# Optimization experiments

Hardware: AMD Instinct MI355X
Metric: run time of the kernel (lower is better)

The kernel has to match this reference:

```python
"""Hybrid autoregressive decoder trunk: DEPTH post-norm (DeepNorm) layers. Each layer is ONE adaLN-conditioned mixer sub-layer with four parallel head groups (Hymba-style) reading the same modulated input through one combined input projection:
  A  short gated convolution (LFM2 style)            512 ch  (4 heads x 128)
  B  dilated sliding-window attention (LongNet mix)  512 ch  (8 heads x 64), T5 relative bias
  C  RG-LRU (Griffin/Hawk) after width-4 causal conv 512 ch  (8 block-diagonal heads x 64)
  D  S5 diagonal complex SSM + GLU                   512 ch  (32 groups x 16 ch, 64-dim state each)
Each branch output is multiplied by its own SiLU gate path, the four are concatenated and mapped by one output projection.
x <- LayerNorm(alpha * x + (1 + gate_c) * W_out(concat(branches))).
Inputs: x (BATCH, SEQ, D_MODEL), c (BATCH, D_MODEL), per-layer parameters stacked on a leading DEPTH axis, rel_bias (32, 8) shared by all layers.
Output: (BATCH, SEQ, D_MODEL).
"""
import math
import jax, jax.numpy as jnp
from jax import lax

D_MODEL = 2048
BATCH = 1
SEQ = 8192
DEPTH = 2

D_MIX = D_MODEL
BR = D_MIX // 4
CONV_A_WIDTH = 3
ATT_HEADS = 8
ATT_HEAD_DIM = BR // ATT_HEADS
DILATIONS = ((128, 1), (512, 4), (2048, 16))
BLK = 128
REL_BUCKETS = 32
REL_MAX_DIST = 2048
LRU_HEADS = 8
LRU_HEAD_DIM = BR // LRU_HEADS
CONV_C_WIDTH = 4
LRU_C = 8.0
S5_CH = 16
S5_GROUPS = BR // S5_CH
S5_STATE = 64
N_IN = 4 * BR + 4 * BR + 2 * BR + 2 * BR
ALPHA = (2 * DEPTH) ** 0.25
BETA = (8 * DEPTH) ** -0.25
LN_EPS = 1e-5


def layer_norm(x, g, b):
    xf = x.astype(jnp.float32)
    mu = jnp.mean(xf, axis=-1, keepdims=True)
    var = jnp.mean(jnp.square(xf - mu), axis=-1, keepdims=True)
    return ((xf - mu) * lax.rsqrt(var + LN_EPS)).astype(x.dtype) * g + b


def causal_dwconv(x, w):
    """Depthwise causal conv over positions. x (B,S,C), w (K,C); w[K-1] hits the current position."""
    K = w.shape[0]
    S = x.shape[1]
    xp = jnp.pad(x, ((0, 0), (K - 1, 0), (0, 0)))
    y = xp[:, :S] * w[0]
    for j in range(1, K):
        y = y + xp[:, j:j + S] * w[j]
    return y


def t5_bucket(dist):
    """Causal T5 relative-position bucket for non-negative int distances."""
    max_exact = REL_BUCKETS // 2
    nf = jnp.maximum(dist, 1).astype(jnp.float32)
    large = max_exact + (jnp.log(nf / max_exact) / math.log(REL_MAX_DIST / max_exact)
                         * (REL_BUCKETS - max_exact)).astype(jnp.int32)
    large = jnp.minimum(large, REL_BUCKETS - 1)
    return jnp.where(dist < max_exact, dist, large)


def dilated_group(q, k, v, rel_bias, window, dil):
    """One (window, dilation) pattern: query t attends to t, t-d, ..., t-window.
    Positions are gathered by stride into d residue subsequences; on each, a banded causal
    window of span = window//d is evaluated with 128-query blocks against [previous, current] key blocks.
    q,k,v (B,S,H,hd) -> o (B,S,H,hd), lse (B,S,H) float32."""
    Bsz, S, H, hd = q.shape
    span = window // dil
    assert span <= BLK
    unit = dil * BLK
    S_pad = -(-S // unit) * unit
    nb = S_pad // unit
    pad = ((0, 0), (0, S_pad - S), (0, 0), (0, 0))

    def split(t):
        return jnp.pad(t, pad).reshape(Bsz, nb, BLK, dil, H, hd)

    def with_prev(t):
        prev = jnp.pad(t, ((0, 0), (1, 0), (0, 0), (0, 0), (0, 0), (0, 0)))[:, :-1]
        return jnp.concatenate([prev, t], axis=2)

    qb = split(q)
    kk = with_prev(split(k))
    vv = with_prev(split(v))
    s = jnp.einsum('bnirhd,bnjrhd->bnrhij', qb, kk).astype(jnp.float32)

    i = jnp.arange(BLK)[:, None]
    j = jnp.arange(2 * BLK)[None, :]
    delta = i + BLK - j
    bucket = t5_bucket(jnp.clip(delta, 0, span) * dil)
    bias = jnp.transpose(rel_bias[bucket], (2, 0, 1)).astype(jnp.float32)
    valid = (delta >= 0) & (delta <= span)
    has_prev = (jnp.arange(nb)[:, None, None] > 0) | (j >= BLK)[None]
    mask = valid[None] & has_prev

    s = jnp.where(mask[None, :, None, None], s + bias, -1e30)
    m = jnp.max(s, axis=-1, keepdims=True)
    p = jnp.exp(s - m)
    l = jnp.sum(p, axis=-1, keepdims=True)
    o = jnp.einsum('bnrhij,bnjrhd->bnirhd', (p / l).astype(v.dtype), vv)
    lse = (m + jnp.log(l))[..., 0]
    lse = jnp.transpose(lse, (0, 1, 4, 2, 3)).reshape(Bsz, S_pad, H)[:, :S]
    o = o.reshape(Bsz, S_pad, H, hd)[:, :S]
    return o, lse


def dilated_attention(q, k, v, rel_bias):
    """LongNet mixture: combine the dilation patterns weighted by their softmax denominators."""
    outs, lses = [], []
    for window, dil in DILATIONS:
        o, lse = dilated_group(q, k, v, rel_bias, window, dil)
        outs.append(o)
        lses.append(lse)
    w = jax.nn.softmax(jnp.stack(lses, axis=0), axis=0)
    return jnp.einsum('gbsh,gbshd->bshd', w.astype(q.dtype), jnp.stack(outs, axis=0))


def linear_combine(e1, e2):
    a1, b1 = e1
    a2, b2 = e2
    return a1 * a2, a2 * b1 + b2


def complex_combine(e1, e2):
    ar1, ai1, br1, bi1 = e1
    ar2, ai2, br2, bi2 = e2
    return (ar2 * ar1 - ai2 * ai1,
            ar2 * ai1 + ai2 * ar1,
            ar2 * br1 - ai2 * bi1 + br2,
            ar2 * bi1 + ai2 * br1 + bi2)


def rglru_branch(xb, conv_w, conv_b, wa, ba, wx, bx, lam):
    """Griffin recurrent branch: causal conv4 -> RG-LRU. xb (B,S,BR)."""
    Bsz, S, _ = xb.shape
    xc = causal_dwconv(xb, conv_w) + conv_b
    xh = xc.reshape(Bsz, S, LRU_HEADS, LRU_HEAD_DIM)
    r = jax.nn.sigmoid(jnp.einsum('bshi,hij->bshj', xh, wa).reshape(Bsz, S, BR) + ba)
    ig = jax.nn.sigmoid(jnp.einsum('bshi,hij->bshj', xh, wx).reshape(Bsz, S, BR) + bx)
    log_a = -LRU_C * r * jax.nn.softplus(-lam)
    a = jnp.exp(log_a)
    mult = jnp.sqrt(-jnp.expm1(2.0 * log_a))
    _, h = lax.associative_scan(linear_combine, (a, mult * ig * xc), axis=1)
    return h


def s5_branch(u, lam_re, lam_im, log_dt, b_re, b_im, c_re, c_im, d_skip, w_glu, b_glu):
    """S5: per channel group of 16, a 64-dim complex diagonal state (ZOH), y = Re(C x) + D u, GELU, GLU."""
    Bsz, S, _ = u.shape
    ug = u.reshape(Bsz, S, S5_GROUPS, S5_CH)
    dt = jnp.exp(log_dt)[:, None]
    mag = jnp.exp(lam_re * dt)
    ab_re = mag * jnp.cos(lam_im * dt)
    ab_im = mag * jnp.sin(lam_im * dt)
    den = lam_re * lam_re + lam_im * lam_im
    f_re = ((ab_re - 1.0) * lam_re + ab_im * lam_im) / den
    f_im = (ab_im * lam_re - (ab_re - 1.0) * lam_im) / den
    bb_re = f_re[..., None] * b_re - f_im[..., None] * b_im
    bb_im = f_re[..., None] * b_im + f_im[..., None] * b_re
    bu_re = jnp.einsum('bsgc,gpc->bsgp', ug, bb_re)
    bu_im = jnp.einsum('bsgc,gpc->bsgp', ug, bb_im)
    a_re = jnp.broadcast_to(ab_re, bu_re.shape)
    a_im = jnp.broadcast_to(ab_im, bu_im.shape)
    _, _, x_re, x_im = lax.associative_scan(complex_combine, (a_re, a_im, bu_re, bu_im), axis=1)
    y = jnp.einsum('gcp,bsgp->bsgc', c_re, x_re) - jnp.einsum('gcp,bsgp->bsgc', c_im, x_im)
    y = y.reshape(Bsz, S, BR) + d_skip * u
    y = jax.nn.gelu(y)
    return y * jax.nn.sigmoid(y @ w_glu + b_glu)


def setup_inputs(seed: int = 0) -> dict:
    key = jax.random.key(seed)
    ks = jax.random.split(key, 32)

    def nrm(k, shape, scale):
        return scale * jax.random.normal(k, shape, jnp.float32)

    HD = LRU_HEAD_DIM
    a_c = jax.random.uniform(ks[13], (DEPTH, BR), jnp.float32, minval=0.9, maxval=0.999)
    a0 = a_c ** (1.0 / LRU_C)
    lru_lambda = jnp.log(a0) - jnp.log1p(-a0)
    n_idx = jnp.arange(S5_STATE, dtype=jnp.float32)
    return {
        "x": nrm(ks[0], (BATCH, SEQ, D_MODEL), 1.0),
        "c": nrm(ks[1], (BATCH, D_MODEL), 1.0),
        "rel_bias": nrm(ks[2], (REL_BUCKETS, ATT_HEADS), 0.5),
        "w_ada": nrm(ks[3], (DEPTH, D_MODEL, 3 * D_MODEL), 0.1 * D_MODEL ** -0.5),
        "b_ada": nrm(ks[4], (DEPTH, 3 * D_MODEL), 0.01),
        "w_in": nrm(ks[5], (DEPTH, D_MODEL, N_IN), D_MODEL ** -0.5),
        "conv_a": nrm(ks[6], (DEPTH, CONV_A_WIDTH, BR), CONV_A_WIDTH ** -0.5),
        "conv_c": nrm(ks[7], (DEPTH, CONV_C_WIDTH, BR), CONV_C_WIDTH ** -0.5),
        "conv_c_b": nrm(ks[8], (DEPTH, BR), 0.01),
        "lru_wa": nrm(ks[9], (DEPTH, LRU_HEADS, HD, HD), HD ** -0.5),
        "lru_ba": nrm(ks[10], (DEPTH, BR), 0.01),
        "lru_wx": nrm(ks[11], (DEPTH, LRU_HEADS, HD, HD), HD ** -0.5),
        "lru_bx": nrm(ks[12], (DEPTH, BR), 0.01),
        "lru_lambda": lru_lambda,
        "s5_lam_re": -0.5 + nrm(ks[14], (DEPTH, S5_GROUPS, S5_STATE), 0.01),
        "s5_lam_im": jnp.pi * n_idx + nrm(ks[15], (DEPTH, S5_GROUPS, S5_STATE), 0.01),
        "s5_log_dt": jax.random.uniform(ks[16], (DEPTH, S5_GROUPS), jnp.float32,
                                        minval=math.log(1e-3), maxval=math.log(1e-1)),
        "s5_b_re": nrm(ks[17], (DEPTH, S5_GROUPS, S5_STATE, S5_CH), (2 * S5_CH) ** -0.5),
        "s5_b_im": nrm(ks[18], (DEPTH, S5_GROUPS, S5_STATE, S5_CH), (2 * S5_CH) ** -0.5),
        "s5_c_re": nrm(ks[19], (DEPTH, S5_GROUPS, S5_CH, S5_STATE), (2 * S5_STATE) ** -0.5),
        "s5_c_im": nrm(ks[20], (DEPTH, S5_GROUPS, S5_CH, S5_STATE), (2 * S5_STATE) ** -0.5),
        "s5_d": nrm(ks[21], (DEPTH, BR), 1.0),
        "s5_w_glu": nrm(ks[22], (DEPTH, BR, BR), BR ** -0.5),
        "s5_b_glu": nrm(ks[23], (DEPTH, BR), 0.01),
        "w_out": nrm(ks[24], (DEPTH, D_MIX, D_MODEL), BETA * D_MIX ** -0.5),
        "ln_g": 1.0 + nrm(ks[25], (DEPTH, D_MODEL), 0.01),
        "ln_b": nrm(ks[26], (DEPTH, D_MODEL), 0.01),
    }


def reference(x, c, rel_bias, w_ada, b_ada, w_in, conv_a, conv_c, conv_c_b, lru_wa, lru_ba,
              lru_wx, lru_bx, lru_lambda, s5_lam_re, s5_lam_im, s5_log_dt, s5_b_re, s5_b_im,
              s5_c_re, s5_c_im, s5_d, s5_w_glu, s5_b_glu, w_out, ln_g, ln_b):
    Bsz, S, _ = x.shape
    cond = jax.nn.silu(c)
    for l in range(DEPTH):
        ada = cond @ w_ada[l] + b_ada[l]
        shift, scale, gate = jnp.split(ada, 3, axis=-1)
        h = x * (1.0 + scale[:, None]) + shift[:, None]
        proj = h @ w_in[l]
        pa, pb, pc, pd = jnp.split(proj, [4 * BR, 8 * BR, 10 * BR], axis=-1)

        a_b, a_c, a_x, a_g = jnp.split(pa, 4, axis=-1)
        y_a = a_b * causal_dwconv(a_c * a_x, conv_a[l]) * jax.nn.silu(a_g)

        q, k, v, b_g = jnp.split(pb, 4, axis=-1)
        q = q.reshape(Bsz, S, ATT_HEADS, ATT_HEAD_DIM) * (ATT_HEAD_DIM ** -0.5)
        k = k.reshape(Bsz, S, ATT_HEADS, ATT_HEAD_DIM)
        v = v.reshape(Bsz, S, ATT_HEADS, ATT_HEAD_DIM)
        y_b = dilated_attention(q, k, v, rel_bias).reshape(Bsz, S, BR) * jax.nn.silu(b_g)

        c_x, c_g = jnp.split(pc, 2, axis=-1)
        y_c = rglru_branch(c_x, conv_c[l], conv_c_b[l], lru_wa[l], lru_ba[l], lru_wx[l],
                           lru_bx[l], lru_lambda[l]) * jax.nn.silu(c_g)

        d_u, d_g = jnp.split(pd, 2, axis=-1)
        y_d = s5_branch(d_u, s5_lam_re[l], s5_lam_im[l], s5_log_dt[l], s5_b_re[l], s5_b_im[l],
                        s5_c_re[l], s5_c_im[l], s5_d[l], s5_w_glu[l], s5_b_glu[l]) * jax.nn.silu(d_g)

        y = jnp.concatenate([y_a, y_b, y_c, y_d], axis=-1) @ w_out[l]
        x = layer_norm(ALPHA * x + (1.0 + gate[:, None]) * y, ln_g[l], ln_b[l])
    return x
```

## Files before the change

kernel.hip:

```cpp
#include <hip/hip_runtime.h>
#include <cstdio>
#include <cstdint>
namespace pg8 {
#define PG8_LAS __attribute__((address_space(3)))
typedef unsigned short bf16_t;
typedef short bf16x8 __attribute__((ext_vector_type(8)));
typedef float f32x4 __attribute__((ext_vector_type(4)));
typedef unsigned u32x4 __attribute__((ext_vector_type(4)));
constexpr int BM = 256, BK = 64, HALF = 128, HTB = HALF * BK * 2  , STAGE_BYTES = 8 * HTB, NXCD = 8, WGM = 8;

__host__ __device__ __forceinline__ int lds_byte(int r, int c) { const int st = (r >> 4) * 2 + (c >> 5), rr = r & 15, cc = c & 31, ob = rr * 64 + cc * 2; return st * 1024 + (ob ^ (((ob >> 9) & 1) << 5)); }
__host__ __device__ __forceinline__ void stage_rc(int b, int& R, int& C) { const int st = b / 1024, sb = b % 1024, swz = sb ^ (((sb >> 9) & 1) << 5); R = (st >> 1) * 16 + swz / 64; C = (st & 1) * 32 + (swz % 64) / 2; }
__host__ __device__ __forceinline__ int perm32(int rho) { const int n = rho >> 4, i = rho & 15; return 8 * (i >> 2) + 4 * n + (i & 3); }

struct Unit { int pm, pn; };
struct Gemm { const bf16_t* A; const bf16_t* Bt; int M, N, K; };

struct StaticOrder {
    int nM, nN, nwg, G, c;
    __host__ __device__ void init(int M, int N, int G_, int c_) { nM = M / BM; nN = N / BM; nwg = nM * nN; G = G_; c = c_; }
    __host__ __device__ bool next(int i, Unit& u) const {
        const long L = (long)i * G + c; if (L >= nwg) return false;
        int wgid = (int)L; { const int q = nwg / NXCD, r = nwg % NXCD, xcd = wgid % NXCD, off = wgid / NXCD; wgid = (xcd < r ? xcd * (q + 1) : r * (q + 1) + (xcd - r) * q) + off; }
        const int nig = WGM * nN, gid = wgid / nig, fm = gid * WGM, gsz = (nM - fm) < WGM ? (nM - fm) : WGM;
        u.pm = fm + ((wgid % nig) % gsz); u.pn = (wgid % nig) / gsz; return true;
    }
    __device__ __forceinline__ void a_ready(const Unit&) const {}
    __device__ __forceinline__ void done(const Unit&) const {}
};

__device__ __forceinline__ unsigned cvt_pk_bf16(float lo, float hi) { unsigned r; asm volatile("v_cvt_pk_bf16_f32 %0, %1, %2" : "=v"(r) : "v"(lo), "v"(hi)); return r; }
typedef float f32x2 __attribute__((ext_vector_type(2)));

__device__ __forceinline__ float silu_f(float v) { return v * __builtin_amdgcn_rcpf(1.0f + __expf(-v)); }
__device__ __forceinline__ float sigm_f(float v) { return __builtin_amdgcn_rcpf(1.0f + __expf(-v)); }
__device__ __forceinline__ float bflo(unsigned w) { return __uint_as_float(w << 16); }
__device__ __forceinline__ float bfhi(unsigned w) { return __uint_as_float(w & 0xffff0000u); }

struct EpiProj {
    static constexpr bool PERM = true, AFTER_DRAIN = false;
    bf16_t* O; int ldc;
    __device__ __forceinline__ void operator()(const f32x4 (&acc)[2][2][4][2], const Unit& u, int wr, int wc, int fr, int fq) const {
        const int row0 = u.pm * BM + wr * 64 + fr, col0 = u.pn * BM + wc * 32 + 8 * fq;
        const int pn = u.pn; const bool gate = (pn == 6) | (pn == 7) | (pn == 14) | (pn == 15) | (pn == 18) | (pn == 19) | (pn == 22) | (pn == 23);
#pragma unroll
        for (int ai = 0; ai < 2; ++ai)
#pragma unroll
            for (int m = 0; m < 4; ++m) { bf16_t* rowp = O + (size_t)(row0 + ai * HALF + m * 16) * ldc + col0;
#pragma unroll
                for (int bj = 0; bj < 2; ++bj) { f32x4 v0 = acc[ai][bj][m][0], v1 = acc[ai][bj][m][1];
                    if (gate) {
#pragma unroll
                        for (int j = 0; j < 4; ++j) { v0[j] = silu_f(v0[j]); v1[j] = silu_f(v1[j]); } }
                    u32x4 w; w.x = cvt_pk_bf16(v0[0], v0[1]); w.y = cvt_pk_bf16(v0[2], v0[3]); w.z = cvt_pk_bf16(v1[0], v1[1]); w.w = cvt_pk_bf16(v1[2], v1[3]);
                    *(u32x4*)(rowp + bj * HALF) = w; } }
    }
};
struct EpiGlu {
    static constexpr bool PERM = true, AFTER_DRAIN = false;
    bf16_t* O; int ldo; const bf16_t* Y; int ldy; const bf16_t* G; int ldg; const float* bias;
    __device__ __forceinline__ void operator()(const f32x4 (&acc)[2][2][4][2], const Unit& u, int wr, int wc, int fr, int fq) const {
        const int row0 = u.pm * BM + wr * 64 + fr, col0 = u.pn * BM + wc * 32 + 8 * fq;
        f32x4 bv[2][2];
#pragma unroll
        for (int bj = 0; bj < 2; ++bj)
#pragma unroll
            for (int n = 0; n < 2; ++n) bv[bj][n] = *(const f32x4*)(bias + col0 + bj * HALF + 4 * n);
#pragma unroll
        for (int ai = 0; ai < 2; ++ai)
#pragma unroll
            for (int m = 0; m < 4; ++m) { const size_t row = (size_t)(row0 + ai * HALF + m * 16);
#pragma unroll
                for (int bj = 0; bj < 2; ++bj) { const int col = col0 + bj * HALF;
                    const u32x4 yv = *(const u32x4*)(Y + row * ldy + col), gv = *(const u32x4*)(G + row * ldg + col);
                    const f32x4 v0 = acc[ai][bj][m][0] + bv[bj][0], v1 = acc[ai][bj][m][1] + bv[bj][1];
                    u32x4 w;
                    w.x = cvt_pk_bf16(bflo(yv.x) * sigm_f(v0[0]) * bflo(gv.x), bfhi(yv.x) * sigm_f(v0[1]) * bfhi(gv.x));
                    w.y = cvt_pk_bf16(bflo(yv.y) * sigm_f(v0[2]) * bflo(gv.y), bfhi(yv.y) * sigm_f(v0[3]) * bfhi(gv.y));
                    w.z = cvt_pk_bf16(bflo(yv.z) * sigm_f(v1[0]) * bflo(gv.z), bfhi(yv.z) * sigm_f(v1[1]) * bfhi(gv.z));
                    w.w = cvt_pk_bf16(bflo(yv.w) * sigm_f(v1[2]) * bflo(gv.w), bfhi(yv.w) * sigm_f(v1[3]) * bfhi(gv.w));
                    *(u32x4*)(O + row * ldo + col) = w; } }
    }
};
struct EpiRes {
    static constexpr bool PERM = false, AFTER_DRAIN = false;
    const float* X; float* Z; int ldc; const float* gate; float alpha;
    __device__ __forceinline__ void operator()(const f32x4 (&acc)[2][2][4][2], const Unit& u, int wr, int wc, int fr, int fq) const {
        const int row0 = u.pm * BM + wr * 64 + fr, col0 = u.pn * BM + wc * 32 + 4 * fq;
        f32x4 gv[2][2];
#pragma unroll
        for (int bj = 0; bj < 2; ++bj)
#pragma unroll
            for (int n = 0; n < 2; ++n) gv[bj][n] = *(const f32x4*)(gate + col0 + bj * HALF + n * 16) + 1.0f;
#pragma unroll
        for (int ai = 0; ai < 2; ++ai)
#pragma unroll
            for (int m = 0; m < 4; ++m) { const size_t off = (size_t)(row0 + ai * HALF + m * 16) * ldc + col0;
#pragma unroll
                for (int bj = 0; bj < 2; ++bj)
#pragma unroll
                    for (int n = 0; n < 2; ++n) { const f32x4 xv = *(const f32x4*)(X + off + bj * HALF + n * 16);
                        *(f32x4*)(Z + off + bj * HALF + n * 16) = xv * alpha + gv[bj][n] * acc[ai][bj][m][n]; } }
    }
};

template <class Epi, class Sched, bool ALIGN_EPI = false, bool SP2 = false>
__device__ __forceinline__ void gemm_phase(PG8_LAS unsigned char* lds, const Gemm g, const Sched& S, const Epi& E) {
    int tid_ = threadIdx.x; asm volatile("" : "+v"(tid_));
    const int tid = tid_, wid = __builtin_amdgcn_readfirstlane(tid >> 6), lane = tid & 63, wr = wid >> 2, wc = wid & 3, fr = lane & 15, fq = lane >> 4;
    const int K = g.K, nt = K / BK;
    unsigned voffA[2], voffB[2];
#pragma unroll
    for (int i = 0; i < 2; ++i) { int R, C; stage_rc(tid * 16 + i * 8192, R, C); const int Rb = Epi::PERM ? ((R & ~31) + perm32(R & 31)) : R;
        voffA[i] = (unsigned)(R * K + C) * 2u; voffB[i] = (unsigned)(Rb * K + C) * 2u; }
    const size_t kstep = (size_t)(BK * 2);
    const size_t hstep = (size_t)HALF * K * 2;
    const size_t tstep = 2 * hstep;
    const unsigned ldsw = (unsigned)wid * 1024u;
    const int aoff = lds_byte(wr * 64 + fr, fq * 8), boff = lds_byte(wc * 32 + fr, fq * 8);
#define PG8_SA(b, h) (((b) * 2 + (h)) * HTB)
#define PG8_SB(b, h) ((4 + (b) * 2 + (h)) * HTB)
#define PG8_STAGE(bufoff, gbase, voff) do { _Pragma("unroll") for (int _i = 0; _i < 2; ++_i) \
        __builtin_amdgcn_global_load_lds((const unsigned*)((const char*)(gbase) + (voff)[_i]), (PG8_LAS unsigned*)(lds + (bufoff) + ldsw + _i * 8192), 16, 0, 0); } while (0)
#define PG8_LDA(dst, b, h) do { _Pragma("unroll") for (int m = 0; m < 4; ++m) _Pragma("unroll") for (int k = 0; k < 2; ++k) dst[m][k] = *(const PG8_LAS bf16x8*)(lds + PG8_SA(b, h) + aoff + m * 2048 + k * 1024); } while (0)
#define PG8_LDB(dst, b, h) do { _Pragma("unroll") for (int n = 0; n < 2; ++n) _Pragma("unroll") for (int k = 0; k < 2; ++k) dst[n][k] = *(const PG8_LAS bf16x8*)(lds + PG8_SB(b, h) + boff + n * 2048 + k * 1024); } while (0)
#define PG8_MMA(ai, bj, At, Bt) do { __builtin_amdgcn_s_setprio(1); _Pragma("unroll") for (int m = 0; m < 4; ++m) _Pragma("unroll") for (int n = 0; n < 2; ++n) _Pragma("unroll") for (int k = 0; k < 2; ++k) \
        acc[ai][bj][m][n] = __builtin_amdgcn_mfma_f32_16x16x32_bf16(Bt[n][k], At[m][k], acc[ai][bj][m][n], 0, 0, 0); __builtin_amdgcn_s_setprio(0); } while (0)
#define PG8_WAIT_V(n) asm volatile("s_waitcnt vmcnt(" #n ")" ::: "memory")
#define PG8_WAIT_L(n) asm volatile("s_waitcnt lgkmcnt(" #n ")" ::: "memory")
#define PG8_BAR __builtin_amdgcn_s_barrier()
#define PG8_SCHED __builtin_amdgcn_sched_barrier(0)
    Unit cur, nxt; int ui = 0;
    if (!S.next(0, cur)) return;
    f32x4 acc[2][2][4][2];
#pragma unroll
    for (int a = 0; a < 2; ++a)
#pragma unroll
        for (int b = 0; b < 2; ++b)
#pragma unroll
            for (int m = 0; m < 4; ++m)
#pragma unroll
                for (int n = 0; n < 2; ++n) acc[a][b][m][n] = (f32x4){0.f, 0.f, 0.f, 0.f};
    bf16x8 At[4][2], B0[2][2], B1[2][2];
    const char* cA = (const char*)g.A + (size_t)cur.pm * tstep; const char* cB = (const char*)g.Bt + (size_t)cur.pn * tstep;
    S.a_ready(cur);
    if constexpr (SP2) {
        PG8_STAGE(PG8_SB(0, 0), cB, voffB); PG8_STAGE(PG8_SB(0, 1), cB + hstep, voffB); PG8_STAGE(PG8_SA(0, 0), cA, voffA); PG8_STAGE(PG8_SA(0, 1), cA + hstep, voffA);
        if (wr == 1) PG8_BAR;
        PG8_WAIT_V(2); PG8_BAR;
        PG8_STAGE(PG8_SB(1, 0), cB + kstep, voffB); PG8_STAGE(PG8_SA(1, 0), cA + kstep, voffA); PG8_STAGE(PG8_SB(1, 1), cB + hstep + kstep, voffB);
        PG8_WAIT_V(6); PG8_BAR;
    } else {
        PG8_STAGE(PG8_SB(0, 0), cB, voffB); PG8_STAGE(PG8_SA(0, 0), cA, voffA); PG8_STAGE(PG8_SB(0, 1), cB + hstep, voffB); PG8_STAGE(PG8_SA(0, 1), cA + hstep, voffA);
        if (wr == 1) PG8_BAR;
        PG8_WAIT_V(4); PG8_BAR;
        PG8_STAGE(PG8_SB(1, 0), cB + kstep, voffB); PG8_STAGE(PG8_SA(1, 0), cA + kstep, voffA); PG8_STAGE(PG8_SB(1, 1), cB + hstep + kstep, voffB);
        PG8_WAIT_V(6); PG8_BAR;
    }
    for (;;) {
        const bool has_next = S.next(ui + 1, nxt);
        const char* nA = has_next ? (const char*)g.A + (size_t)nxt.pm * tstep : cA; const char* nB = has_next ? (const char*)g.Bt + (size_t)nxt.pn * tstep : cB;
        for (int t = 0; t < nt; t += 2) {
            const bool last = (t == nt - 2);
            const char* a1 = cA + (size_t)(t + 1) * kstep;
            const char* a2 = last ? nA : cA + (size_t)(t + 2) * kstep; const char* b2 = last ? nB : cB + (size_t)(t + 2) * kstep;
            const char* a3 = a2 + kstep; const char* b3 = b2 + kstep;
            if (last && has_next) S.a_ready(nxt);
            if constexpr (SP2) {
            PG8_LDB(B0, 0, 0); PG8_LDB(B1, 0, 1); PG8_SCHED; PG8_LDA(At, 0, 0); PG8_STAGE(PG8_SA(1, 1), a1 + hstep, voffA);
            PG8_WAIT_V(8); PG8_WAIT_L(0); PG8_BAR; PG8_MMA(0, 0, At, B0); PG8_MMA(0, 1, At, B1); PG8_BAR; PG8_SCHED;
            PG8_LDA(At, 0, 1); PG8_STAGE(PG8_SB(0, 0), b2, voffB); PG8_STAGE(PG8_SB(0, 1), b2 + hstep, voffB); PG8_STAGE(PG8_SA(0, 0), a2, voffA);
            PG8_WAIT_V(8); PG8_WAIT_L(0); PG8_BAR; PG8_MMA(1, 0, At, B0); PG8_MMA(1, 1, At, B1); PG8_BAR; PG8_SCHED;
            PG8_LDB(B0, 1, 0); PG8_LDB(B1, 1, 1); PG8_SCHED; PG8_LDA(At, 1, 0); PG8_STAGE(PG8_SA(0, 1), a2 + hstep, voffA);
            PG8_WAIT_V(8); PG8_WAIT_L(0); PG8_BAR; PG8_MMA(0, 0, At, B0); PG8_MMA(0, 1, At, B1); PG8_BAR; PG8_SCHED;
            PG8_LDA(At, 1, 1); PG8_STAGE(PG8_SB(1, 0), b3, voffB); PG8_STAGE(PG8_SB(1, 1), b3 + hstep, voffB); PG8_STAGE(PG8_SA(1, 0), a3, voffA);
            PG8_WAIT_V(8); PG8_WAIT_L(0); PG8_BAR; PG8_MMA(1, 0, At, B0); PG8_MMA(1, 1, At, B1); PG8_BAR; PG8_SCHED;
            } else {
            PG8_LDB(B0, 0, 0); PG8_SCHED; PG8_LDA(At, 0, 0); PG8_STAGE(PG8_SA(1, 1), a1 + hstep, voffA);
            PG8_WAIT_L(8); PG8_BAR; PG8_WAIT_L(0); PG8_MMA(0, 0, At, B0); PG8_BAR; PG8_SCHED;
            PG8_LDB(B1, 0, 1); PG8_STAGE(PG8_SB(0, 0), b2, voffB);
            PG8_BAR; PG8_WAIT_L(0); PG8_MMA(0, 1, At, B1); PG8_BAR;
            PG8_LDA(At, 0, 1); PG8_STAGE(PG8_SA(0, 0), a2, voffA);
            PG8_BAR; PG8_WAIT_L(0); PG8_MMA(1, 0, At, B0); PG8_BAR; PG8_SCHED;
            PG8_STAGE(PG8_SB(0, 1), b2 + hstep, voffB);
            PG8_WAIT_V(6); PG8_BAR; PG8_MMA(1, 1, At, B1); PG8_BAR;
            PG8_LDB(B0, 1, 0); PG8_SCHED; PG8_LDA(At, 1, 0); PG8_STAGE(PG8_SA(0, 1), a2 + hstep, voffA);
            PG8_WAIT_L(8); PG8_BAR; PG8_WAIT_L(0); PG8_MMA(0, 0, At, B0); PG8_BAR; PG8_SCHED;
            PG8_LDB(B1, 1, 1); PG8_STAGE(PG8_SB(1, 0), b3, voffB);
            PG8_BAR; PG8_WAIT_L(0); PG8_MMA(0, 1, At, B1); PG8_BAR;
            PG8_LDA(At, 1, 1); PG8_STAGE(PG8_SA(1, 0), a3, voffA);
            PG8_BAR; PG8_WAIT_L(0); PG8_MMA(1, 0, At, B0); PG8_BAR; PG8_SCHED;
            PG8_STAGE(PG8_SB(1, 1), b3 + hstep, voffB);
            PG8_WAIT_V(6); PG8_BAR; PG8_MMA(1, 1, At, B1); PG8_BAR;
            }
        }
        if constexpr (ALIGN_EPI) { if (wr == 0) PG8_BAR; }
        if constexpr (!Epi::AFTER_DRAIN) { E(acc, cur, wr, wc, fr, fq); S.done(cur); }
        if (!has_next) break;
#pragma unroll
        for (int a = 0; a < 2; ++a)
#pragma unroll
            for (int b = 0; b < 2; ++b)
#pragma unroll
                for (int m = 0; m < 4; ++m)
#pragma unroll
                    for (int n = 0; n < 2; ++n) acc[a][b][m][n] = (f32x4){0.f, 0.f, 0.f, 0.f};
        cur = nxt; cA = nA; cB = nB; ++ui;
        if constexpr (ALIGN_EPI) { if (wr == 1) PG8_BAR; }
    }
    PG8_WAIT_V(0);
    if constexpr (!ALIGN_EPI) { if (wr == 0) PG8_BAR; }
    PG8_BAR;
    if constexpr (Epi::AFTER_DRAIN) { E.fused(acc, cur, wr, wc, fr, fq, lds, wid, lane); S.done(cur); }
#undef PG8_SA
#undef PG8_SB
#undef PG8_STAGE
#undef PG8_LDA
#undef PG8_LDB
#undef PG8_MMA
#undef PG8_WAIT_V
#undef PG8_WAIT_L
#undef PG8_BAR
#undef PG8_SCHED
}
}

#ifndef MK_FUSED
#define MK_FUSED 1
#endif
#define GAS __attribute__((address_space(1)))
#define LAS __attribute__((address_space(3)))
typedef unsigned short bf16;
typedef unsigned v4u __attribute__((ext_vector_type(4)));
typedef unsigned v2u __attribute__((ext_vector_type(2)));
typedef float f32x4 __attribute__((ext_vector_type(4)));
typedef float f32x2 __attribute__((ext_vector_type(2)));
typedef float f32x16 __attribute__((ext_vector_type(16)));
typedef short bf16x8 __attribute__((ext_vector_type(8)));
typedef short s16x4 __attribute__((ext_vector_type(4)));
typedef GAS unsigned gu32;

constexpr int NWAVES = 8, NTHR = 512;
constexpr int SEQ = 8192, DM = 2048, NIN = 6144, BR = 512, DEPTH = 2;
constexpr int COL_AB = 0, COL_AC = 512, COL_AX = 1024, COL_AG = 1536, COL_Q = 2048, COL_K = 2560, COL_V = 3072, COL_BG = 3584, COL_CX = 4096, COL_CG = 4608, COL_DU = 5120, COL_DG = 5632;
constexpr float LN_EPS = 1e-5f;
constexpr float ALPHA = 1.41421356237309515f;
constexpr int LRU_LC = 64, LRU_NC = SEQ / LRU_LC;
constexpr int S5_LC = 128, S5_NC = SEQ / S5_LC;
constexpr int ADA_KC = 32;
constexpr size_t MiB = 1u << 20;
constexpr size_t WS_CTL = 0, CTL_ZERO_BYTES = 65536;
constexpr size_t WS_WIN = 2 * MiB;
constexpr size_t WS_WOUT = 50 * MiB;
constexpr size_t WS_WGLU = 66 * MiB;
constexpr size_t WS_LRUW = 67 * MiB;
constexpr size_t WS_S5P = 68 * MiB;
constexpr size_t S5P_LAM1 = 0, S5P_LAML = 16384, S5P_BBT = 65536, S5P_CMT = 262144, S5P_SP8 = 524288, S5P_STRIDE = MiB;
constexpr size_t WS_ADAP = 70 * MiB;
constexpr size_t WS_ADAF = 72 * MiB;
constexpr size_t WS_H = 74 * MiB;
constexpr size_t WS_PROJ = 106 * MiB;
constexpr size_t WS_OG = 202 * MiB;
constexpr size_t WS_LSE = 226 * MiB;
constexpr size_t WS_YG = 227 * MiB;
constexpr size_t WS_LRUC = 235 * MiB;
constexpr size_t WS_S5C = 236 * MiB;
constexpr size_t WS_END = 237 * MiB;
constexpr int CW_BAR = 1024;
constexpr int RING_BYTES = 131072, LDSCTL_OFF = RING_BYTES, MISC_OFF = LDSCTL_OFF + 320, LDS_BYTES = 147456;

#define RLX_AGENT __ATOMIC_RELAXED, __HIP_MEMORY_SCOPE_AGENT
#define LDS_WAIT() asm volatile("s_waitcnt lgkmcnt(0)" ::: "memory")
__device__ __forceinline__ unsigned f2bf(float f) { unsigned u = __builtin_bit_cast(unsigned, f); return (u + 0x7fffu + ((u >> 16) & 1u)) >> 16; }
__device__ __forceinline__ unsigned pk2(float lo, float hi) { return f2bf(lo) | (f2bf(hi) << 16); }
__device__ __forceinline__ float bf2f(unsigned short b) { return __uint_as_float(((unsigned)b) << 16); }
__device__ __forceinline__ float bflo(unsigned w) { return __uint_as_float(w << 16); }
__device__ __forceinline__ float bfhi(unsigned w) { return __uint_as_float(w & 0xffff0000u); }
__device__ __forceinline__ float sigm(float v) { return __builtin_amdgcn_rcpf(1.0f + __expf(-v)); }

#define XB_TMO      128
#define XB_XCNT(j)  (256  + 64 * (j))
#define XB_XSUB(j)  (1280 + 64 * (j))
#define XB_XGEN(j)  (2304 + 64 * (j))
#define XB_TOP      3328
#define XB_TOPGEN   3392
#define XCD_BAR_WORDS 3456
#define XB_SPIN_CAP (1u << 22)
__device__ __forceinline__ unsigned xb_ld(unsigned* p)              { return __hip_atomic_load(p, __ATOMIC_RELAXED, __HIP_MEMORY_SCOPE_AGENT); }
__device__ __forceinline__ unsigned xb_add(unsigned* p, unsigned v) { return __hip_atomic_fetch_add(p, v, __ATOMIC_RELAXED, __HIP_MEMORY_SCOPE_AGENT); }
__device__ __forceinline__ unsigned xb_xcc_id() { return (unsigned)__builtin_amdgcn_s_getreg((3 << 11) | 20) & 0xFu; }
#define XB_SPIN(cond, bar) do { unsigned _sp = 0; while (cond) { __builtin_amdgcn_s_sleep(1); \
    if ((++_sp & 255u) == 0u) { if (xb_ld(&(bar)[XB_TMO])) break; if (_sp > XB_SPIN_CAP) { atomicAdd(&(bar)[XB_TMO], 1u); break; } } } } while (0)
struct XcdBarrier { unsigned* bar; unsigned x; volatile LAS unsigned* st; };
__device__ __forceinline__ XcdBarrier xcd_barrier_post(unsigned* bar, volatile LAS unsigned* st) {
    XcdBarrier b; b.bar = bar; b.x = xb_xcc_id(); b.st = st;
    if (threadIdx.x == 0) (void)xb_add(&bar[XB_XCNT(b.x)], 1u);
    return b;
}
__device__ __forceinline__ void xcd_barrier_complete(unsigned* bar, unsigned x, unsigned& nloc, unsigned& nx) {
    const unsigned G = gridDim.x * gridDim.y * gridDim.z;
    unsigned sum, cnt, mine, sp = 0u;
    for (;;) {
        sum = 0u; cnt = 0u; mine = 0u;
#pragma unroll
        for (unsigned j = 0; j < 16; ++j) { const unsigned c = xb_ld(&bar[XB_XCNT(j)]); sum += c; cnt += (c > 0u) ? 1u : 0u; mine = (j == x) ? c : mine; }
        if (sum == G) break;
        __builtin_amdgcn_s_sleep(1);
        if ((++sp & 255u) == 0u) { if (xb_ld(&bar[XB_TMO])) break; if (sp > XB_SPIN_CAP) { atomicAdd(&bar[XB_TMO], 1u); break; } }
    }
    nloc = mine > 0u ? mine : 1u; nx = cnt > 0u ? cnt : 1u;
}
__device__ __forceinline__ void xcd_barrier(const XcdBarrier& b) {
    asm volatile("s_waitcnt vmcnt(0)" ::: "memory");
    __syncthreads();
    if (threadIdx.x == 0) {
        unsigned* bar = b.bar;
        __builtin_amdgcn_s_waitcnt(0);
        unsigned nloc = b.st[0], nx = b.st[1];
        if (nloc == 0u) { xcd_barrier_complete(bar, b.x, nloc, nx); b.st[0] = nloc; b.st[1] = nx; }
        const unsigned old = xb_add(&bar[XB_XSUB(b.x)], 1u);
        const unsigned gen = old / nloc;
        if (old + 1u == (gen + 1u) * nloc) {
            __builtin_amdgcn_fence(__ATOMIC_RELEASE, "agent");
            asm volatile("s_waitcnt vmcnt(0)" ::: "memory");
            const unsigned og = xb_add(&bar[XB_TOP], 1u);
            const unsigned tg = og / nx;
            if (og + 1u == (tg + 1u) * nx) xb_add(&bar[XB_TOPGEN], 1u);
            else XB_SPIN(xb_ld(&bar[XB_TOPGEN]) == tg, bar);
            __builtin_amdgcn_fence(__ATOMIC_ACQUIRE, "agent");
            xb_add(&bar[XB_XGEN(b.x)], 1u);
            asm volatile("s_waitcnt vmcnt(0)" ::: "memory");
        } else {
            XB_SPIN(xb_ld(&bar[XB_XGEN(b.x)]) == gen, bar);
            __builtin_amdgcn_fence(__ATOMIC_ACQUIRE, "agent");
            asm volatile("s_waitcnt vmcnt(0)" ::: "memory");
        }
    }
    __syncthreads();
}

struct Params { const float* in[27]; float* out; unsigned char* ws; int ph_lo, ph_hi; };
enum { I_X = 0, I_C, I_RELB, I_WADA, I_BADA, I_WIN, I_CONVA, I_CONVC, I_CONVCB, I_LRUWA, I_LRUBA, I_LRUWX, I_LRUBX, I_LRULAM, I_S5LRE, I_S5LIM, I_S5LDT, I_S5BRE, I_S5BIM,
       I_S5CRE, I_S5CIM, I_S5D, I_S5WGLU, I_S5BGLU, I_WOUT, I_LNG, I_LNB };

__device__ __forceinline__ void p0_ada_item(const float* c, const float* w_ada, float* adaP, int item, int lane) {
    const int kc = item & (ADA_KC - 1), rest = item >> 5, cb = rest % 24, l = rest / 24;
    const float* W = w_ada + (size_t)l * DM * NIN + (size_t)(kc * 64) * NIN + cb * 256 + lane * 4;
    f32x4 acc = (f32x4){0.f, 0.f, 0.f, 0.f};
#pragma unroll 8
    for (int k = 0; k < 64; ++k) { const float cv = c[kc * 64 + k]; const float s = cv / (1.0f + expf(-cv)); const f32x4 w = *(const f32x4*)(W + (size_t)k * NIN); acc += w * s; }
    *(f32x4*)(adaP + ((size_t)(kc * 2 + l)) * NIN + cb * 256 + lane * 4) = acc;
}
__device__ __forceinline__ void p0_transpose_item(const float* W, int K, int N, bf16* WT, int row_off, LAS float* scr, int item, int lane) {
    const int nblk = N / 32, kb = item / nblk, nb = item % nblk, k0 = 64 * kb, n0 = 32 * nb;
#pragma unroll 8
    for (int i = 0; i < 32; ++i) { const int kk = 2 * i + (lane >> 5); scr[kk * 33 + (lane & 31)] = W[(size_t)(k0 + kk) * N + n0 + (lane & 31)]; }
    LDS_WAIT(); asm volatile("" ::: "memory");
    const int c = lane & 7;
#pragma unroll
    for (int j = 0; j < 4; ++j) { const int n = (lane >> 3) + 8 * j; const LAS float* s = scr + (8 * c) * 33 + n;
        v4u o; o.x = pk2(s[0 * 33], s[1 * 33]); o.y = pk2(s[2 * 33], s[3 * 33]); o.z = pk2(s[4 * 33], s[5 * 33]); o.w = pk2(s[6 * 33], s[7 * 33]);
        *(GAS v4u*)(WT + (size_t)(row_off + n0 + n) * K + k0 + 8 * c) = o; }
    LDS_WAIT(); asm volatile("" ::: "memory");
}
__device__ __forceinline__ void p0_s5_param(const Params& p, int idx) {
    const int l = idx >> 11, g = (idx >> 6) & 31, pp = idx & 63, lg = l * 32 + g;
    unsigned char* base = p.ws + WS_S5P + (size_t)l * S5P_STRIDE;
    const double dt = exp((double)p.in[I_S5LDT][lg]);
    const double lr = (double)p.in[I_S5LRE][lg * 64 + pp], li = (double)p.in[I_S5LIM][lg * 64 + pp];
    const double mag = exp(lr * dt), th = li * dt; const double ar = mag * cos(th), ai = mag * sin(th);
    const double den = lr * lr + li * li; const double fr = ((ar - 1.0) * lr + ai * li) / den, fi = (ai * lr - (ar - 1.0) * li) / den;
    ((f32x2*)(base + S5P_LAM1))[g * 64 + pp] = (f32x2){(float)ar, (float)ai};
    const double magL = exp(lr * dt * (double)S5_LC), thL = th * (double)S5_LC;
    ((f32x2*)(base + S5P_LAML))[g * 64 + pp] = (f32x2){(float)(magL * cos(thL)), (float)(magL * sin(thL))};
    bf16* bbT = (bf16*)(base + S5P_BBT) + (size_t)g * 128 * 16; bf16* cmT = (bf16*)(base + S5P_CMT) + (size_t)g * 16 * 128;
    const float* bre = p.in[I_S5BRE] + ((size_t)lg * 64 + pp) * 16; const float* bim = p.in[I_S5BIM] + ((size_t)lg * 64 + pp) * 16;
    for (int c = 0; c < 16; ++c) { const double br = bre[c], bi = bim[c];
        bbT[pp * 16 + c] = (bf16)f2bf((float)(fr * br - fi * bi)); bbT[(64 + pp) * 16 + c] = (bf16)f2bf((float)(fr * bi + fi * br)); }
    const float* cre = p.in[I_S5CRE] + (size_t)lg * 16 * 64; const float* cim = p.in[I_S5CIM] + (size_t)lg * 16 * 64;
    for (int c = 0; c < 16; ++c) { cmT[c * 128 + 2 * pp] = (bf16)f2bf(cre[c * 64 + pp]); cmT[c * 128 + 2 * pp + 1] = (bf16)f2bf(-cim[c * 64 + pp]); }
}
__device__ __forceinline__ void phase_p0(const Params& p, LAS unsigned char* lds, int gw, int NGW, int wave, int lane) {
    float* adaP = (float*)(p.ws + WS_ADAP);
    for (int it = gw; it < 2 * 24 * ADA_KC; it += NGW) p0_ada_item(p.in[I_C], p.in[I_WADA], adaP, it, lane);
    LAS float* scr = (LAS float*)(lds + wave * 16384);
    constexpr int I_IN = (DM / 64) * (NIN / 32), I_OUT = (DM / 64) * (DM / 32), I_GLU = (BR / 64) * (BR / 32), I_LRU = 2;
    constexpr int NITEMS = 2 * I_IN + 2 * I_OUT + 2 * I_GLU + 2 * 8 * 2 * I_LRU;
    for (int it = gw; it < NITEMS; it += NGW) {
        int r = it;
        if (r < 2 * I_IN) { const int l = r / I_IN; p0_transpose_item(p.in[I_WIN] + (size_t)l * DM * NIN, DM, NIN, (bf16*)(p.ws + WS_WIN) + (size_t)l * NIN * DM, 0, scr, r % I_IN, lane); continue; } r -= 2 * I_IN;
        if (r < 2 * I_OUT) { const int l = r / I_OUT; p0_transpose_item(p.in[I_WOUT] + (size_t)l * DM * DM, DM, DM, (bf16*)(p.ws + WS_WOUT) + (size_t)l * DM * DM, 0, scr, r % I_OUT, lane); continue; } r -= 2 * I_OUT;
        if (r < 2 * I_GLU) { const int l = r / I_GLU; p0_transpose_item(p.in[I_S5WGLU] + (size_t)l * BR * BR, BR, BR, (bf16*)(p.ws + WS_WGLU) + (size_t)l * BR * BR, 0, scr, r % I_GLU, lane); continue; } r -= 2 * I_GLU;
        { const int item = r & 1, mat = (r >> 1) & 1, lh = r >> 2;
          p0_transpose_item(p.in[mat ? I_LRUWX : I_LRUWA] + (size_t)lh * 64 * 64, 64, 64, (bf16*)(p.ws + WS_LRUW) + (size_t)lh * 128 * 64, mat * 64, scr, item, lane); }
    }
    const int gt = gw * 64 + lane, NGT = NGW * 64;
    for (int i = gt; i < 2 * 32 * 64; i += NGT) p0_s5_param(p, i);
    for (int i = gt; i < 2 * BR; i += NGT) { const int l = i / BR, ch = i % BR; const double lam = (double)p.in[I_LRULAM][i];
        ((float*)(p.ws + WS_S5P + (size_t)l * S5P_STRIDE + S5P_SP8))[ch] = (float)(8.0 * log1p(exp(-lam))); }
}

__device__ __forceinline__ void phase_p1(const Params& p, LAS unsigned char* lds, int bid, int G, int gw, int NGW, int tid, int lane) {
    const float* adaP = (const float*)(p.ws + WS_ADAP); float* adaF = (float*)(p.ws + WS_ADAF);
    LAS float* sv = (LAS float*)lds;
    for (int n = tid; n < 2 * DM; n += NTHR) { float s = p.in[I_BADA][n];
        for (int kc = 0; kc < ADA_KC; ++kc) s += adaP[(size_t)(kc * 2 + 0) * NIN + n];
        sv[n] = (n >= DM) ? 1.0f + s : s; }
    for (int i = bid * NTHR + tid; i < 2 * NIN; i += G * NTHR) { const int l = i / NIN, n = i % NIN; float s = p.in[I_BADA][i];
        for (int kc = 0; kc < ADA_KC; ++kc) s += adaP[(size_t)(kc * 2 + l) * NIN + n];
        adaF[i] = s; }
    __syncthreads();
    const float* x = p.in[I_X]; bf16* h = (bf16*)(p.ws + WS_H);
    for (int row = gw; row < SEQ; row += NGW) {
        const float* xr = x + (size_t)row * DM; bf16* hr = h + (size_t)row * DM;
#pragma unroll
        for (int j = 0; j < 4; ++j) { const int col = j * 512 + lane * 8;
            const f32x4 a = *(const f32x4*)(xr + col), b = *(const f32x4*)(xr + col + 4);
            const f32x4 sa = *(const LAS f32x4*)(sv + col), sb = *(const LAS f32x4*)(sv + col + 4), ca = *(const LAS f32x4*)(sv + DM + col), cb = *(const LAS f32x4*)(sv + DM + col + 4);
            const f32x4 ha = a * ca + sa, hb = b * cb + sb;
            v4u o; o.x = pk2(ha[0], ha[1]); o.y = pk2(ha[2], ha[3]); o.z = pk2(hb[0], hb[1]); o.w = pk2(hb[2], hb[3]);
            *(v4u*)(hr + col) = o; }
    }
}

__device__ __forceinline__ s16x4 vtr(const LAS bf16* pz) { typedef short v4i16_t __attribute__((ext_vector_type(4))); return __builtin_bit_cast(s16x4, __builtin_amdgcn_ds_read_tr16_b64_v4i16((LAS v4i16_t*)pz)); }
__device__ __forceinline__ unsigned cvtpk(float lo, float hi) { typedef __bf16 bf16x2_t __attribute__((ext_vector_type(2))); f32x2 v = {lo, hi}; bf16x2_t b = __builtin_convertvector(v, bf16x2_t); return __builtin_bit_cast(unsigned, b); }
constexpr int ATT_LD = 72;
__device__ __forceinline__ void phase_attn(const Params& p, LAS unsigned char* lds, int bid, int G, int tid, int wave, int lane) {
    LAS bf16* Ks = (LAS bf16*)lds; LAS bf16* Vs = (LAS bf16*)(lds + 256 * ATT_LD * 2); LAS float* biasT = (LAS float*)(lds + 2 * 256 * ATT_LD * 2);
    for (int i = tid; i < 3 * 8 * 129; i += NTHR) { const int grp = i / (8 * 129), rem = i % (8 * 129), hh = rem / 129, d = rem % 129;
        const int dil = grp == 0 ? 1 : (grp == 1 ? 4 : 16); const int dist = d * dil; int bucket;
        if (dist < 16) bucket = dist; else { const float nf = (float)dist; const float v = logf(nf / 16.0f) / 4.852030263919617f * 16.0f; bucket = 16 + (int)v; bucket = bucket < 31 ? bucket : 31; }
        biasT[(grp * 8 + hh) * 132 + d] = p.in[I_RELB][bucket * 8 + hh]; }
    __syncthreads();
    const bf16* proj = (const bf16*)(p.ws + WS_PROJ); bf16* og = (bf16*)(p.ws + WS_OG); float* lse = (float*)(p.ws + WS_LSE);
    const int l15 = lane & 15, g4 = lane >> 4;
    for (int it = bid; it < 1536; it += G) {
        const int grp = it >> 9, rem = it & 511, hh = rem & 7, idx = rem >> 3;
        const int dil = grp == 0 ? 1 : (grp == 1 ? 4 : 16), nbk = 64 / dil, r = idx / nbk, n = idx % nbk;
#pragma unroll
        for (int i = 0; i < 4; ++i) { const int cid = tid + NTHR * i, row = cid >> 3, ch = cid & 7; const int sub = (n - 1) * 128 + row;
            v4u kv = (v4u){0u, 0u, 0u, 0u}, vv = (v4u){0u, 0u, 0u, 0u};
            if (sub >= 0) { const size_t tok = (size_t)sub * dil + r; kv = *(const v4u*)(proj + tok * NIN + COL_K + hh * 64 + ch * 8); vv = *(const v4u*)(proj + tok * NIN + COL_V + hh * 64 + ch * 8); }
            *(LAS v4u*)(Ks + row * ATT_LD + ch * 8) = kv; *(LAS v4u*)(Vs + row * ATT_LD + ch * 8) = vv; }
        __syncthreads();
        const int iq = 16 * wave + l15; const size_t tokq = (size_t)(n * 128 + iq) * dil + r;
        bf16x8 qf[2];
#pragma unroll
        for (int s = 0; s < 2; ++s) qf[s] = *(const bf16x8*)(proj + tokq * NIN + COL_Q + hh * 64 + 32 * s + 8 * g4);
        f32x4 sc[10];
#pragma unroll
        for (int t = 0; t < 10; ++t) { int kt = wave + t; kt = kt < 15 ? kt : 15;
            const bf16x8 a0 = *(const LAS bf16x8*)(Ks + (kt * 16 + l15) * ATT_LD + 8 * g4), a1 = *(const LAS bf16x8*)(Ks + (kt * 16 + l15) * ATT_LD + 32 + 8 * g4);
            f32x4 acc = (f32x4){0.f, 0.f, 0.f, 0.f};
            acc = __builtin_amdgcn_mfma_f32_16x16x32_bf16(a0, qf[0], acc, 0, 0, 0);
            acc = __builtin_amdgcn_mfma_f32_16x16x32_bf16(a1, qf[1], acc, 0, 0, 0);
            sc[t] = acc; }
        const LAS float* bt = biasT + (grp * 8 + hh) * 132;
        float mx = -3.0e38f;
#pragma unroll
        for (int t = 0; t < 10; ++t)
#pragma unroll
            for (int q = 0; q < 4; ++q) { const int delta = l15 + 128 - 16 * t - 4 * g4 - q; const int j = 16 * (wave + t) + 4 * g4 + q;
                const bool valid = (delta >= 0) & (delta <= 128) & ((n > 0) | (j >= 128));
                const int dc = delta < 0 ? 0 : (delta > 128 ? 128 : delta);
                const float v = valid ? sc[t][q] * 0.125f + bt[dc] : -1.0e30f; sc[t][q] = v; mx = fmaxf(mx, v); }
        mx = fmaxf(mx, __shfl_xor(mx, 16)); mx = fmaxf(mx, __shfl_xor(mx, 32));
        float ls = 0.f;
#pragma unroll
        for (int t = 0; t < 10; ++t)
#pragma unroll
            for (int q = 0; q < 4; ++q) { const float e = __expf(sc[t][q] - mx); sc[t][q] = e; ls += e; }
        ls += __shfl_xor(ls, 16); ls += __shfl_xor(ls, 32);
        f32x4 o[4];
#pragma unroll
        for (int d0 = 0; d0 < 4; ++d0) o[d0] = (f32x4){0.f, 0.f, 0.f, 0.f};
        const int vq = l15 >> 2, vp = lane & 3;
#pragma unroll
        for (int pp = 0; pp < 5; ++pp) { const int ta = 2 * pp, tb = 2 * pp + 1; int ka = wave + ta, kb = wave + tb; ka = ka < 15 ? ka : 15; kb = kb < 15 ? kb : 15;
            v4u pw; pw.x = cvtpk(sc[ta][0], sc[ta][1]); pw.y = cvtpk(sc[ta][2], sc[ta][3]); pw.z = cvtpk(sc[tb][0], sc[tb][1]); pw.w = cvtpk(sc[tb][2], sc[tb][3]);
            const bf16x8 pf = __builtin_bit_cast(bf16x8, pw);
#pragma unroll
            for (int d0 = 0; d0 < 4; ++d0) { const s16x4 lo = vtr(Vs + (ka * 16 + 4 * g4 + vq) * ATT_LD + d0 * 16 + 4 * vp), hi = vtr(Vs + (kb * 16 + 4 * g4 + vq) * ATT_LD + d0 * 16 + 4 * vp);
                const bf16x8 vf = (bf16x8){lo[0], lo[1], lo[2], lo[3], hi[0], hi[1], hi[2], hi[3]};
                o[d0] = __builtin_amdgcn_mfma_f32_16x16x32_bf16(vf, pf, o[d0], 0, 0, 0); } }
        const float inv = 1.0f / ls;
        bf16* orow = og + ((size_t)grp * SEQ + tokq) * BR + hh * 64 + 4 * g4;
#pragma unroll
        for (int d0 = 0; d0 < 4; ++d0) { v2u w; w.x = pk2(o[d0][0] * inv, o[d0][1] * inv); w.y = pk2(o[d0][2] * inv, o[d0][3] * inv); *(v2u*)(orow + d0 * 16) = w; }
        if (g4 == 0) lse[((size_t)grp * SEQ + tokq) * 8 + hh] = mx + logf(ls);
        __syncthreads();
    }
}

__device__ __forceinline__ void phase_mixa(const Params& p, int l, int bid, int G, int tid) {
    const bf16* proj = (const bf16*)(p.ws + WS_PROJ); bf16* cat = (bf16*)(p.ws + WS_H);
    const int co = (tid & 63) * 8, tq = tid >> 6;
    float w[3][8];
#pragma unroll
    for (int j = 0; j < 3; ++j)
#pragma unroll
        for (int e = 0; e < 8; ++e) w[j][e] = p.in[I_CONVA][((size_t)l * 3 + j) * BR + co + e];
    for (int it = bid; it < SEQ / 32; it += G) {
        const int tb = it * 32 + tq * 4;
        float pr[6][8];
#pragma unroll
        for (int k = 0; k < 6; ++k) { const int tok = tb - 2 + k;
            if (tok >= 0) { const v4u a = *(const v4u*)(proj + (size_t)tok * NIN + COL_AC + co), b = *(const v4u*)(proj + (size_t)tok * NIN + COL_AX + co);
                pr[k][0] = bflo(a.x) * bflo(b.x); pr[k][1] = bfhi(a.x) * bfhi(b.x); pr[k][2] = bflo(a.y) * bflo(b.y); pr[k][3] = bfhi(a.y) * bfhi(b.y);
                pr[k][4] = bflo(a.z) * bflo(b.z); pr[k][5] = bfhi(a.z) * bfhi(b.z); pr[k][6] = bflo(a.w) * bflo(b.w); pr[k][7] = bfhi(a.w) * bfhi(b.w); }
            else {
#pragma unroll
                for (int e = 0; e < 8; ++e) pr[k][e] = 0.f; } }
#pragma unroll
        for (int k = 0; k < 4; ++k) { const size_t tok = (size_t)(tb + k);
            const v4u ab = *(const v4u*)(proj + tok * NIN + COL_AB + co), ag = *(const v4u*)(proj + tok * NIN + COL_AG + co);
            float y[8];
#pragma unroll
            for (int e = 0; e < 8; ++e) y[e] = w[0][e] * pr[k][e] + w[1][e] * pr[k + 1][e] + w[2][e] * pr[k + 2][e];
            v4u o;
            o.x = pk2(y[0] * bflo(ab.x) * bflo(ag.x), y[1] * bfhi(ab.x) * bfhi(ag.x)); o.y = pk2(y[2] * bflo(ab.y) * bflo(ag.y), y[3] * bfhi(ab.y) * bfhi(ag.y));
            o.z = pk2(y[4] * bflo(ab.z) * bflo(ag.z), y[5] * bfhi(ab.z) * bfhi(ag.z)); o.w = pk2(y[6] * bflo(ab.w) * bflo(ag.w), y[7] * bfhi(ab.w) * bfhi(ag.w));
            *(v4u*)(cat + tok * DM + co) = o; }
    }
}
__device__ __forceinline__ void phase_attn_combine(const Params& p, int bid, int G, int tid) {
    const bf16* proj = (const bf16*)(p.ws + WS_PROJ); bf16* cat = (bf16*)(p.ws + WS_H); const bf16* og = (const bf16*)(p.ws + WS_OG); const float* lse = (const float*)(p.ws + WS_LSE);
    for (int it = bid; it < SEQ / 32; it += G) {
#pragma unroll
        for (int i = 0; i < 4; ++i) { const int pair = tid + NTHR * i; const size_t tok = (size_t)it * 32 + (pair >> 6); const int oc = pair & 63, hh = oc >> 3;
            const float l0 = lse[(0 * (size_t)SEQ + tok) * 8 + hh], l1 = lse[(1 * (size_t)SEQ + tok) * 8 + hh], l2 = lse[(2 * (size_t)SEQ + tok) * 8 + hh];
            const float m = fmaxf(l0, fmaxf(l1, l2)); float w0 = __expf(l0 - m), w1 = __expf(l1 - m), w2 = __expf(l2 - m); const float inv = 1.0f / (w0 + w1 + w2); w0 *= inv; w1 *= inv; w2 *= inv;
            const v4u a = *(const v4u*)(og + (0 * (size_t)SEQ + tok) * BR + oc * 8), b = *(const v4u*)(og + (1 * (size_t)SEQ + tok) * BR + oc * 8), c = *(const v4u*)(og + (2 * (size_t)SEQ + tok) * BR + oc * 8);
            const v4u gt = *(const v4u*)(proj + tok * NIN + COL_BG + oc * 8);
            v4u o;
            o.x = pk2((w0 * bflo(a.x) + w1 * bflo(b.x) + w2 * bflo(c.x)) * bflo(gt.x), (w0 * bfhi(a.x) + w1 * bfhi(b.x) + w2 * bfhi(c.x)) * bfhi(gt.x));
            o.y = pk2((w0 * bflo(a.y) + w1 * bflo(b.y) + w2 * bflo(c.y)) * bflo(gt.y), (w0 * bfhi(a.y) + w1 * bfhi(b.y) + w2 * bfhi(c.y)) * bfhi(gt.y));
            o.z = pk2((w0 * bflo(a.z) + w1 * bflo(b.z) + w2 * bflo(c.z)) * bflo(gt.z), (w0 * bfhi(a.z) + w1 * bfhi(b.z) + w2 * bfhi(c.z)) * bfhi(gt.z));
            o.w = pk2((w0 * bflo(a.w) + w1 * bflo(b.w) + w2 * bflo(c.w)) * bflo(gt.w), (w0 * bfhi(a.w) + w1 * bfhi(b.w) + w2 * bfhi(c.w)) * bfhi(gt.w));
            *(v4u*)(cat + tok * DM + BR + oc * 8) = o; }
    }
}

constexpr int LRU_XB_LD = 72;
constexpr int LRU_WAVE_LDS = 32 * 64 * 4 + 32 * LRU_XB_LD * 2;
template <bool PASS2>
__device__ __forceinline__ void lru_item(const Params& p, int l, LAS unsigned char* wl, int c, int hd, int lane) {
    LAS float* xcf = (LAS float*)wl; LAS bf16* xcb = (LAS bf16*)(wl + 32 * 64 * 4);
    const bf16* proj = (const bf16*)(p.ws + WS_PROJ); bf16* cat = (bf16*)(p.ws + WS_H);
    float* lruA = (float*)(p.ws + WS_LRUC); float* lruH = lruA + LRU_NC * BR;
    const bf16* wT = (const bf16*)(p.ws + WS_LRUW) + (size_t)(l * 8 + hd) * 128 * 64;
    const float* sp8 = (const float*)(p.ws + WS_S5P + (size_t)l * S5P_STRIDE + S5P_SP8);
    const int s = lane & 31, hf = lane >> 5, chl = hd * 64 + lane;
    float cw[4];
#pragma unroll
    for (int j = 0; j < 4; ++j) cw[j] = p.in[I_CONVC][((size_t)l * 4 + j) * BR + chl];
    const float cbias = p.in[I_CONVCB][(size_t)l * BR + chl];
    float ba[2], bx[2], sp[2], H[2], Ap[2];
#pragma unroll
    for (int e = 0; e < 2; ++e) { const int ch = hd * 64 + s + 32 * e; ba[e] = p.in[I_LRUBA][(size_t)l * BR + ch]; bx[e] = p.in[I_LRUBX][(size_t)l * BR + ch]; sp[e] = sp8[ch]; H[e] = 0.f; Ap[e] = 1.f; }
    if (PASS2) {
#pragma unroll
        for (int e = 0; e < 2; ++e) { const int ch = hd * 64 + s + 32 * e; float h = 0.f;
#pragma unroll 8
            for (int cc = 0; cc < c; ++cc) h = lruA[(size_t)cc * BR + ch] * h + lruH[(size_t)cc * BR + ch];
            H[e] = h; }
    }
    const int t00 = c * LRU_LC;
    float xm3 = 0.f, xm2 = 0.f, xm1 = 0.f;
    if (t00 > 0) { xm3 = bf2f(proj[(size_t)(t00 - 3) * NIN + COL_CX + chl]); xm2 = bf2f(proj[(size_t)(t00 - 2) * NIN + COL_CX + chl]); xm1 = bf2f(proj[(size_t)(t00 - 1) * NIN + COL_CX + chl]); }
    for (int tile = 0; tile < LRU_LC / 32; ++tile) {
        const int t0 = t00 + tile * 32;
#pragma unroll 8
        for (int t = 0; t < 32; ++t) { const float xv = bf2f(proj[(size_t)(t0 + t) * NIN + COL_CX + chl]);
            const float xc = cw[0] * xm3 + cw[1] * xm2 + cw[2] * xm1 + cw[3] * xv + cbias; xm3 = xm2; xm2 = xm1; xm1 = xv;
            xcf[t * 64 + lane] = xc; xcb[t * LRU_XB_LD + lane] = (bf16)f2bf(xc); }
        LDS_WAIT(); asm volatile("" ::: "memory");
        bf16x8 af[4];
#pragma unroll
        for (int ks = 0; ks < 4; ++ks) af[ks] = *(const LAS bf16x8*)(xcb + s * LRU_XB_LD + ks * 16 + 8 * hf);
#pragma unroll
        for (int e = 0; e < 2; ++e) {
            f32x16 accr, acci;
#pragma unroll
            for (int q = 0; q < 16; ++q) { accr[q] = 0.f; acci[q] = 0.f; }
#pragma unroll
            for (int ks = 0; ks < 4; ++ks) { const bf16x8 br = *(const bf16x8*)(wT + (size_t)(32 * e + s) * 64 + ks * 16 + 8 * hf), bi = *(const bf16x8*)(wT + (size_t)(64 + 32 * e + s) * 64 + ks * 16 + 8 * hf);
                accr = __builtin_amdgcn_mfma_f32_32x32x16_bf16(af[ks], br, accr, 0, 0, 0); acci = __builtin_amdgcn_mfma_f32_32x32x16_bf16(af[ks], bi, acci, 0, 0, 0); }
            float av[16], bv[16];
#pragma unroll
            for (int q = 0; q < 16; ++q) { const int tt = (q & 3) + 8 * (q >> 2) + 4 * hf;
                const float rg = sigm(accr[q] + ba[e]), ig = sigm(acci[q] + bx[e]);
                const float la = -rg * sp[e]; const float a = __expf(la); const float z = 2.0f * la;
                const float em = z * (1.0f + z * (1.0f / 2.0f) * (1.0f + z * (1.0f / 3.0f) * (1.0f + z * 0.25f * (1.0f + z * 0.2f * (1.0f + z * (1.0f / 6.0f) * (1.0f + z * (1.0f / 7.0f)))))));
                const float one_m = (z > -0.3f) ? -em : (1.0f - __expf(z));
                av[q] = a; bv[q] = sqrtf(one_m) * ig * xcf[tt * 64 + s + 32 * e]; }
            float h = H[e];
#pragma unroll
            for (int j = 0; j < 4; ++j) {
                float e0 = h;
#pragma unroll
                for (int q = 0; q < 4; ++q) e0 = av[4 * j + q] * e0 + bv[4 * j + q];
                const float e0o = __shfl_xor(e0, 32);
                float xs = hf ? e0o : h;
#pragma unroll
                for (int q = 0; q < 4; ++q) { xs = av[4 * j + q] * xs + bv[4 * j + q]; bv[4 * j + q] = xs; }
                const float xo = __shfl_xor(xs, 32);
                h = hf ? xs : xo;
            }
            H[e] = h;
            if (!PASS2) { float pa = 1.f;
#pragma unroll
                for (int q = 0; q < 16; ++q) pa *= av[q];
                pa *= __shfl_xor(pa, 32); Ap[e] *= pa; }
            else {
#pragma unroll
                for (int q = 0; q < 16; ++q) { const int tt = (q & 3) + 8 * (q >> 2) + 4 * hf; const size_t tok = (size_t)(t0 + tt); const int ch = hd * 64 + s + 32 * e;
                    const float gsv = bf2f(proj[tok * NIN + COL_CG + ch]);
                    cat[tok * DM + 2 * BR + ch] = (bf16)f2bf(bv[q] * gsv); } }
        }
        LDS_WAIT(); asm volatile("" ::: "memory");
    }
    if (!PASS2 && hf == 0) {
#pragma unroll
        for (int e = 0; e < 2; ++e) { const int ch = hd * 64 + s + 32 * e; lruA[(size_t)c * BR + ch] = Ap[e]; lruH[(size_t)c * BR + ch] = H[e]; } }
}

constexpr int S5_X_LD = 136;
constexpr int S5_WAVE_LDS = 32 * S5_X_LD * 2;
template <bool PASS2>
__device__ __forceinline__ void s5_item(const Params& p, int l, LAS unsigned char* wl, int c, int g, int lane) {
    LAS bf16* Xt = (LAS bf16*)wl;
    const bf16* proj = (const bf16*)(p.ws + WS_PROJ); bf16* yg = (bf16*)(p.ws + WS_YG); float* s5x = (float*)(p.ws + WS_S5C);
    const unsigned char* pb = p.ws + WS_S5P + (size_t)l * S5P_STRIDE;
    const f32x2* lam1 = (const f32x2*)(pb + S5P_LAM1) + g * 64; const f32x2* lamL = (const f32x2*)(pb + S5P_LAML) + g * 64;
    const bf16* bbT = (const bf16*)(pb + S5P_BBT) + (size_t)g * 128 * 16; const bf16* cmT = (const bf16*)(pb + S5P_CMT) + (size_t)g * 16 * 128;
    const int s = lane & 31, hf = lane >> 5, l15 = lane & 15, g4 = lane >> 4;
    bf16x8 bb[4];
#pragma unroll
    for (int nb = 0; nb < 4; ++nb) bb[nb] = *(const bf16x8*)(bbT + (size_t)(nb * 32 + s) * 16 + 8 * hf);
    float lr[2], li[2], xr[2], xi[2];
#pragma unroll
    for (int e = 0; e < 2; ++e) { const f32x2 v = lam1[s + 32 * e]; lr[e] = v.x; li[e] = v.y; xr[e] = 0.f; xi[e] = 0.f; }
    if (PASS2) {
#pragma unroll
        for (int e = 0; e < 2; ++e) { const f32x2 v = lamL[s + 32 * e]; const float ar = v.x, ai = v.y; float hr = 0.f, hi = 0.f; const int pidx = s + 32 * e;
#pragma unroll 8
            for (int cc = 0; cc < c; ++cc) { const float ur = s5x[((size_t)cc * 32 + g) * 128 + pidx], ui = s5x[((size_t)cc * 32 + g) * 128 + 64 + pidx];
                const float nr = ar * hr - ai * hi + ur, ni = ar * hi + ai * hr + ui; hr = nr; hi = ni; }
            xr[e] = hr; xi[e] = hi; }
    }
    bf16x8 cm[4]; float dsk = 0.f;
    if (PASS2) {
#pragma unroll
        for (int ks = 0; ks < 4; ++ks) cm[ks] = *(const bf16x8*)(cmT + (size_t)l15 * 128 + ks * 32 + 8 * g4);
        dsk = p.in[I_S5D][(size_t)l * BR + g * 16 + l15];
    }
    for (int tile = 0; tile < S5_LC / 32; ++tile) {
        const int t0 = c * S5_LC + tile * 32;
        const bf16x8 uf = *(const bf16x8*)(proj + (size_t)(t0 + s) * NIN + COL_DU + g * 16 + 8 * hf);
        f32x16 zero16;
#pragma unroll
        for (int q = 0; q < 16; ++q) zero16[q] = 0.f;
#pragma unroll
        for (int e = 0; e < 2; ++e) {
            f32x16 br = __builtin_amdgcn_mfma_f32_32x32x16_bf16(uf, bb[e], zero16, 0, 0, 0);
            f32x16 bi = __builtin_amdgcn_mfma_f32_32x32x16_bf16(uf, bb[2 + e], zero16, 0, 0, 0);
            float hr = xr[e], hi = xi[e]; const float ar = lr[e], ai = li[e];
#pragma unroll
            for (int j = 0; j < 4; ++j) {
                float er = hr, ei = hi;
#pragma unroll
                for (int q = 0; q < 4; ++q) { const float nr = ar * er - ai * ei + br[4 * j + q], ni = ar * ei + ai * er + bi[4 * j + q]; er = nr; ei = ni; }
                const float ero = __shfl_xor(er, 32), eio = __shfl_xor(ei, 32);
                float sr = hf ? ero : hr, si = hf ? eio : hi;
#pragma unroll
                for (int q = 0; q < 4; ++q) { const float nr = ar * sr - ai * si + br[4 * j + q], ni = ar * si + ai * sr + bi[4 * j + q]; sr = nr; si = ni;
                    if (PASS2) { const int tt = q + 8 * j + 4 * hf; *(LAS unsigned*)(Xt + tt * S5_X_LD + 2 * (s + 32 * e)) = pk2(sr, si); } }
                const float sro = __shfl_xor(sr, 32), sio = __shfl_xor(si, 32);
                hr = hf ? sr : sro; hi = hf ? si : sio;
            }
            xr[e] = hr; xi[e] = hi;
        }
        if (PASS2) {
            LDS_WAIT(); asm volatile("" ::: "memory");
#pragma unroll
            for (int rt = 0; rt < 2; ++rt) {
                f32x4 acc = (f32x4){0.f, 0.f, 0.f, 0.f};
#pragma unroll
                for (int ks = 0; ks < 4; ++ks) { const bf16x8 a = *(const LAS bf16x8*)(Xt + (rt * 16 + l15) * S5_X_LD + ks * 32 + 8 * g4);
                    acc = __builtin_amdgcn_mfma_f32_16x16x32_bf16(a, cm[ks], acc, 0, 0, 0); }
#pragma unroll
                for (int q = 0; q < 4; ++q) { const size_t tok = (size_t)(t0 + rt * 16 + 4 * g4 + q); const float u = bf2f(proj[tok * NIN + COL_DU + g * 16 + l15]);
                    const float y = acc[q] + dsk * u; const float yy = y * sigm(1.5957691216057308f * (y + 0.044715f * y * y * y));
                    yg[tok * BR + g * 16 + l15] = (bf16)f2bf(yy); }
            }
            LDS_WAIT(); asm volatile("" ::: "memory");
        }
    }
    if (!PASS2 && hf == 0) {
#pragma unroll
        for (int e = 0; e < 2; ++e) { s5x[((size_t)c * 32 + g) * 128 + s + 32 * e] = xr[e]; s5x[((size_t)c * 32 + g) * 128 + 64 + s + 32 * e] = xi[e]; } }
}

__device__ __forceinline__ void phase_ln(const Params& p, int l, int gw, int NGW, int lane) {
    float* z = p.out; bf16* h = (bf16*)(p.ws + WS_H); const float* lg = p.in[I_LNG] + (size_t)l * DM; const float* lb = p.in[I_LNB] + (size_t)l * DM;
    const float* adaF = (const float*)(p.ws + WS_ADAF) + (size_t)(l + 1 < DEPTH ? l + 1 : l) * NIN;
    for (int row = gw; row < SEQ; row += NGW) {
        float* zr = z + (size_t)row * DM + 4 * lane;
        f32x4 v[8]; float s = 0.f;
#pragma unroll
        for (int j = 0; j < 8; ++j) { v[j] = *(const f32x4*)(zr + 256 * j); s += (v[j][0] + v[j][1]) + (v[j][2] + v[j][3]); }
#pragma unroll
        for (int o = 1; o < 64; o <<= 1) s += __shfl_xor(s, o);
        const float mean = s * (1.0f / DM); float q = 0.f;
#pragma unroll
        for (int j = 0; j < 8; ++j) { v[j] = v[j] - mean; q += (v[j][0] * v[j][0] + v[j][1] * v[j][1]) + (v[j][2] * v[j][2] + v[j][3] * v[j][3]); }
#pragma unroll
        for (int o = 1; o < 64; o <<= 1) q += __shfl_xor(q, o);
        const float rstd = 1.0f / sqrtf(q * (1.0f / DM) + LN_EPS);
#pragma unroll
        for (int j = 0; j < 8; ++j) { const int col = 4 * lane + 256 * j; const f32x4 gg = *(const f32x4*)(lg + col), bb = *(const f32x4*)(lb + col);
            const f32x4 o = v[j] * rstd * gg + bb; *(f32x4*)(zr + 256 * j) = o;
            if (l + 1 < DEPTH) { const f32x4 sh = *(const f32x4*)(adaF + col), sc = *(const f32x4*)(adaF + DM + col); const f32x4 hv = o * (sc + 1.0f) + sh;
                v2u w; w.x = pk2(hv[0], hv[1]); w.y = pk2(hv[2], hv[3]); *(v2u*)(h + (size_t)row * DM + col) = w; } }
    }
}

constexpr int NPHASE = 2 + 6 * DEPTH;
__global__ void __launch_bounds__(NTHR, 2) mk_fwd(Params p_) {
    extern __shared__ __attribute__((aligned(16))) unsigned char lds_raw[];
    LAS unsigned char* lds = (LAS unsigned char*)lds_raw;
    const int G = gridDim.x, bid = blockIdx.x;
    const int vcu = (G % 8 == 0) ? (bid % 8) * (G / 8) + bid / 8 : bid;
    const int NGW = G * NWAVES;
    volatile LAS unsigned* MISC = (volatile LAS unsigned*)(lds + MISC_OFF);
    for (int u = threadIdx.x; u < (LDS_BYTES - LDSCTL_OFF) / 4; u += NTHR) ((LAS unsigned*)(lds + LDSCTL_OFF))[u] = 0u;
#define IDS() int tid = threadIdx.x; asm volatile("" : "+v"(tid)); const int lane = tid & 63, wave = __builtin_amdgcn_readfirstlane(tid >> 6), gw = vcu * NWAVES + wave; (void)lane; (void)gw; \
              Params p = p_; { unsigned long long z_ = 0; asm volatile("" : "+s"(z_)); p.ws = p_.ws + z_; }
    __syncthreads();
    XcdBarrier bar; bar.bar = (unsigned*)(p_.ws + WS_CTL) + CW_BAR; bar.x = 0; bar.st = nullptr;
    const int lo = p_.ph_lo, hi = p_.ph_hi;
    if (hi - lo > 1) bar = xcd_barrier_post((unsigned*)(p_.ws + WS_CTL) + CW_BAR, MISC + 8);
#ifndef PHMASK
#define PHMASK 0x1FFF
#endif
#define EN(t) (((PHMASK) >> (t)) & 1)
#define IN(k) (lo <= (k) && (k) < hi)
#define SEAM(k) do { if (IN(k) && IN((k) + 1)) xcd_barrier(bar); } while (0)
    if (EN(0) && IN(0)) { IDS(); phase_p0(p, lds, gw, NGW, wave, lane); } SEAM(0);
    if (EN(1) && IN(1)) { IDS(); phase_p1(p, lds, vcu, G, gw, NGW, tid, lane); } SEAM(1);
#pragma unroll
    for (int l = 0; l < DEPTH; ++l) {
        const int pb = 2 + 6 * l;
        if (EN(2) && IN(pb + 0)) { IDS();
            pg8::Gemm g{(const pg8::bf16_t*)(p.ws + WS_H), (const pg8::bf16_t*)(p.ws + WS_WIN) + (size_t)l * NIN * DM, SEQ, NIN, DM}; pg8::StaticOrder S; S.init(SEQ, NIN, G, bid);
            pg8::EpiProj E{(pg8::bf16_t*)(p.ws + WS_PROJ), NIN};
            pg8::gemm_phase<pg8::EpiProj, pg8::StaticOrder, true, true>(lds, g, S, E);
        } SEAM(pb + 0);
        if (IN(pb + 1)) { IDS();
            if (EN(3)) phase_attn(p, lds, vcu, G, tid, wave, lane);
            __syncthreads();
            if (EN(4)) for (int it = gw; it < LRU_NC * 8; it += NGW) lru_item<false>(p, l, lds + wave * LRU_WAVE_LDS, it >> 3, it & 7, lane);
            __syncthreads();
            if (EN(5)) for (int it = gw; it < S5_NC * 32; it += NGW) s5_item<false>(p, l, lds + wave * S5_WAVE_LDS, it >> 5, it & 31, lane);
            if (EN(6)) phase_mixa(p, l, vcu, G, tid);
        } SEAM(pb + 1);
        if (IN(pb + 2)) { IDS();
            if (EN(7)) for (int it = gw; it < S5_NC * 32; it += NGW) s5_item<true>(p, l, lds + wave * S5_WAVE_LDS, it >> 5, it & 31, lane);
            __syncthreads();
            if (EN(8)) for (int it = gw; it < LRU_NC * 8; it += NGW) lru_item<true>(p, l, lds + wave * LRU_WAVE_LDS, it >> 3, it & 7, lane);
            if (EN(9)) phase_attn_combine(p, vcu, G, tid);
        } SEAM(pb + 2);
        if (EN(10) && IN(pb + 3)) { IDS();
            __syncthreads();
            pg8::Gemm g{(const pg8::bf16_t*)(p.ws + WS_YG), (const pg8::bf16_t*)(p.ws + WS_WGLU) + (size_t)l * BR * BR, SEQ, BR, BR}; pg8::StaticOrder S; S.init(SEQ, BR, G, bid);
            pg8::EpiGlu E{(pg8::bf16_t*)(p.ws + WS_H) + 3 * BR, DM, (const pg8::bf16_t*)(p.ws + WS_YG), BR, (const pg8::bf16_t*)(p.ws + WS_PROJ) + COL_DG, NIN, p.in[I_S5BGLU] + (size_t)l * BR};
            pg8::gemm_phase<pg8::EpiGlu, pg8::StaticOrder, true, true>(lds, g, S, E);
        } SEAM(pb + 3);
        if (EN(11) && IN(pb + 4)) { IDS();
            pg8::Gemm g{(const pg8::bf16_t*)(p.ws + WS_H), (const pg8::bf16_t*)(p.ws + WS_WOUT) + (size_t)l * DM * DM, SEQ, DM, DM}; pg8::StaticOrder S; S.init(SEQ, DM, G, bid);
            pg8::EpiRes E{l == 0 ? p.in[I_X] : p.out, p.out, DM, (const float*)(p.ws + WS_ADAF) + (size_t)l * NIN + 2 * DM, ALPHA};
            pg8::gemm_phase<pg8::EpiRes, pg8::StaticOrder, true, true>(lds, g, S, E);
        } SEAM(pb + 4);
        if (EN(12) && IN(pb + 5)) { IDS(); phase_ln(p, l, gw, NGW, lane); } SEAM(pb + 5);
    }
#undef IN
#undef EN
#undef IDS
#undef SEAM
}

extern "C" void kernel_launch(void* const* d_in, const int* in_sizes, int n_in, void* d_out, int out_size, void* d_ws, size_t ws_size, hipStream_t stream) {
    static int grid = 0;
    if (grid == 0) {
        if (n_in != 27 || out_size != SEQ * DM || ws_size < WS_END) { fprintf(stderr, "kernel_launch: unexpected problem (n_in %d, out %d, ws %zu); nothing launched\n", n_in, out_size, ws_size); grid = -1; return; }
        int dev = 0, cus = 0, per_cu = 0;
        if (hipGetDevice(&dev) != hipSuccess || hipDeviceGetAttribute(&cus, hipDeviceAttributeMultiprocessorCount, dev) != hipSuccess) { grid = -1; return; }
        if (hipFuncSetAttribute((const void*)mk_fwd, hipFuncAttributeMaxDynamicSharedMemorySize, LDS_BYTES) != hipSuccess) { fprintf(stderr, "kernel_launch: hipFuncSetAttribute failed\n"); grid = -1; return; }
        if (hipOccupancyMaxActiveBlocksPerMultiprocessor(&per_cu, (const void*)mk_fwd, NTHR, LDS_BYTES) != hipSuccess || per_cu < 1) { fprintf(stderr, "kernel_launch: occupancy query says %d blocks per CU\n", per_cu); }
        (void)hipGetLastError();
        grid = cus;
    }
    if (grid < 0) return;
    (void)hipMemsetAsync((char*)d_ws + WS_CTL, 0, CTL_ZERO_BYTES, stream);
    Params a{};
    for (int i = 0; i < 27; ++i) a.in[i] = (const float*)d_in[i];
    a.out = (float*)d_out; a.ws = (unsigned char*)d_ws;
#if MK_FUSED
    a.ph_lo = 0; a.ph_hi = NPHASE;
    hipLaunchKernelGGL(mk_fwd, dim3(grid), dim3(NTHR), LDS_BYTES, stream, a);
#else
    for (int k = 0; k < NPHASE; ++k) { a.ph_lo = k; a.ph_hi = k + 1; hipLaunchKernelGGL(mk_fwd, dim3(grid), dim3(NTHR), LDS_BYTES, stream, a); }
#endif
}
```

Measured before the change: 1.170 ms.

## Restructure RG-LRU into block-cooperative chunks, prefetch attention tiles, batch S5 carry loads

The RG-LRU scan moves from per-wave 64-token chunks to per-block 256-token chunks. Each of the 8 waves handles 32 tokens, and partial carries are combined through LDS. The pass-2 carry prefix is split across lanes, and the gated output store is vectorized. Attention now prefetches the next K/V/Q tile into registers while the current one computes. The S5 pass-2 carry loop batches loads 16 chunks at a time. The residual epilogue writes to a separate workspace buffer so the LayerNorm no longer works in place, and REP/SEAMREP debug macros are added. The changes trade extra registers and block syncs for fewer serial dependencies and better memory overlap.

```diff
diff --git a/kernel.hip b/kernel.hip
--- a/kernel.hip
+++ b/kernel.hip
@@ -245,7 +245,7 @@
 constexpr int COL_AB = 0, COL_AC = 512, COL_AX = 1024, COL_AG = 1536, COL_Q = 2048, COL_K = 2560, COL_V = 3072, COL_BG = 3584, COL_CX = 4096, COL_CG = 4608, COL_DU = 5120, COL_DG = 5632;
 constexpr float LN_EPS = 1e-5f;
 constexpr float ALPHA = 1.41421356237309515f;
-constexpr int LRU_LC = 64, LRU_NC = SEQ / LRU_LC;
+constexpr int LRU_LC = 256, LRU_NC = SEQ / LRU_LC;
 constexpr int S5_LC = 128, S5_NC = SEQ / S5_LC;
 constexpr int ADA_KC = 32;
 constexpr size_t MiB = 1u << 20;
@@ -265,7 +265,8 @@
 constexpr size_t WS_YG = 227 * MiB;
 constexpr size_t WS_LRUC = 235 * MiB;
 constexpr size_t WS_S5C = 236 * MiB;
-constexpr size_t WS_END = 237 * MiB;
+constexpr size_t WS_Z = 240 * MiB;
+constexpr size_t WS_END = 304 * MiB;
 constexpr int CW_BAR = 1024;
 constexpr int RING_BYTES = 131072, LDSCTL_OFF = RING_BYTES, MISC_OFF = LDSCTL_OFF + 320, LDS_BYTES = 147456;
 
@@ -435,19 +436,23 @@
     __syncthreads();
     const bf16* proj = (const bf16*)(p.ws + WS_PROJ); bf16* og = (bf16*)(p.ws + WS_OG); float* lse = (float*)(p.ws + WS_LSE);
     const int l15 = lane & 15, g4 = lane >> 4;
+    v4u kreg[4], vreg[4]; bf16x8 qreg[2];
+#define ATT_DECODE(it_) const int grp = (it_) >> 9, rem = (it_) & 511, hh = rem & 7, idx = rem >> 3; const int dil = grp == 0 ? 1 : (grp == 1 ? 4 : 16), nbk = 64 / dil, r = idx / nbk, n = idx % nbk;
+#define ATT_LOAD(it_) do { ATT_DECODE(it_) \
+        _Pragma("unroll") for (int i = 0; i < 4; ++i) { const int cid = tid + NTHR * i, row = cid >> 3, ch = cid & 7; const int sub = (n - 1) * 128 + row; const bool ok = sub >= 0; \
+            const size_t tok = (size_t)(ok ? sub : 0) * dil + r; const v4u kv = *(const v4u*)(proj + tok * NIN + COL_K + hh * 64 + ch * 8), vv = *(const v4u*)(proj + tok * NIN + COL_V + hh * 64 + ch * 8); \
+            kreg[i] = ok ? kv : (v4u){0u, 0u, 0u, 0u}; vreg[i] = ok ? vv : (v4u){0u, 0u, 0u, 0u}; } \
+        const size_t tq_ = (size_t)(n * 128 + 16 * wave + l15) * dil + r; \
+        _Pragma("unroll") for (int s = 0; s < 2; ++s) qreg[s] = *(const bf16x8*)(proj + tq_ * NIN + COL_Q + hh * 64 + 32 * s + 8 * g4); } while (0)
+    if (bid < 1536) ATT_LOAD(bid);
     for (int it = bid; it < 1536; it += G) {
-        const int grp = it >> 9, rem = it & 511, hh = rem & 7, idx = rem >> 3;
-        const int dil = grp == 0 ? 1 : (grp == 1 ? 4 : 16), nbk = 64 / dil, r = idx / nbk, n = idx % nbk;
-#pragma unroll
-        for (int i = 0; i < 4; ++i) { const int cid = tid + NTHR * i, row = cid >> 3, ch = cid & 7; const int sub = (n - 1) * 128 + row;
-            v4u kv = (v4u){0u, 0u, 0u, 0u}, vv = (v4u){0u, 0u, 0u, 0u};
-            if (sub >= 0) { const size_t tok = (size_t)sub * dil + r; kv = *(const v4u*)(proj + tok * NIN + COL_K + hh * 64 + ch * 8); vv = *(const v4u*)(proj + tok * NIN + COL_V + hh * 64 + ch * 8); }
-            *(LAS v4u*)(Ks + row * ATT_LD + ch * 8) = kv; *(LAS v4u*)(Vs + row * ATT_LD + ch * 8) = vv; }
+        ATT_DECODE(it)
+#pragma unroll
+        for (int i = 0; i < 4; ++i) { const int cid = tid + NTHR * i, row = cid >> 3, ch = cid & 7; *(LAS v4u*)(Ks + row * ATT_LD + ch * 8) = kreg[i]; *(LAS v4u*)(Vs + row * ATT_LD + ch * 8) = vreg[i]; }
+        bf16x8 qf[2]; qf[0] = qreg[0]; qf[1] = qreg[1];
         __syncthreads();
+        if (it + G < 1536) ATT_LOAD(it + G);
         const int iq = 16 * wave + l15; const size_t tokq = (size_t)(n * 128 + iq) * dil + r;
-        bf16x8 qf[2];
-#pragma unroll
-        for (int s = 0; s < 2; ++s) qf[s] = *(const bf16x8*)(proj + tokq * NIN + COL_Q + hh * 64 + 32 * s + 8 * g4);
         f32x4 sc[10];
 #pragma unroll
         for (int t = 0; t < 10; ++t) { int kt = wave + t; kt = kt < 15 ? kt : 15;
@@ -491,6 +496,8 @@
         if (g4 == 0) lse[((size_t)grp * SEQ + tokq) * 8 + hh] = mx + logf(ls);
         __syncthreads();
     }
+#undef ATT_LOAD
+#undef ATT_DECODE
 }
 
 __device__ __forceinline__ void phase_mixa(const Params& p, int l, int bid, int G, int tid) {
@@ -544,86 +551,107 @@
 
 constexpr int LRU_XB_LD = 72;
 constexpr int LRU_WAVE_LDS = 32 * 64 * 4 + 32 * LRU_XB_LD * 2;
+constexpr int LRU_COMP_OFF = NWAVES * LRU_WAVE_LDS;
+static_assert(LRU_NC == 32, "the carry composition assumes 32 chunks (8 parts x 4)");
+__device__ __forceinline__ float lru_scan4(const float (&av)[16], float (&bv)[16], float h, int hf, bool keep) {
+#pragma unroll
+    for (int j = 0; j < 4; ++j) {
+        float e0 = h;
+#pragma unroll
+        for (int q = 0; q < 4; ++q) e0 = av[4 * j + q] * e0 + bv[4 * j + q];
+        const float e0o = __shfl_xor(e0, 32);
+        float xs = hf ? e0o : h;
+#pragma unroll
+        for (int q = 0; q < 4; ++q) { xs = av[4 * j + q] * xs + bv[4 * j + q]; if (keep) bv[4 * j + q] = xs; }
+        const float xo = __shfl_xor(xs, 32);
+        h = hf ? xs : xo;
+    }
+    return h;
+}
 template <bool PASS2>
-__device__ __forceinline__ void lru_item(const Params& p, int l, LAS unsigned char* wl, int c, int hd, int lane) {
+__device__ __forceinline__ void lru_block_item(const Params& p, int l, LAS unsigned char* lds, int c, int hd, int wave, int lane) {
+    LAS unsigned char* wl = lds + wave * LRU_WAVE_LDS;
     LAS float* xcf = (LAS float*)wl; LAS bf16* xcb = (LAS bf16*)(wl + 32 * 64 * 4);
+    LAS float* comp = (LAS float*)(lds + LRU_COMP_OFF); LAS float* hin = comp + NWAVES * 64 * 2;
     const bf16* proj = (const bf16*)(p.ws + WS_PROJ); bf16* cat = (bf16*)(p.ws + WS_H);
     float* lruA = (float*)(p.ws + WS_LRUC); float* lruH = lruA + LRU_NC * BR;
     const bf16* wT = (const bf16*)(p.ws + WS_LRUW) + (size_t)(l * 8 + hd) * 128 * 64;
     const float* sp8 = (const float*)(p.ws + WS_S5P + (size_t)l * S5P_STRIDE + S5P_SP8);
     const int s = lane & 31, hf = lane >> 5, chl = hd * 64 + lane;
+    const int t0 = c * LRU_LC + 32 * wave;
+    float cA = 1.f, cH = 0.f;
+    if (PASS2) { const int ch = hd * 64 + wave * 8 + (lane & 7), part = lane >> 3;
+        float a4[4], h4[4];
+#pragma unroll
+        for (int k = 0; k < 4; ++k) { const int cc = part * 4 + k; a4[k] = lruA[(size_t)cc * BR + ch]; h4[k] = lruH[(size_t)cc * BR + ch]; }
+#pragma unroll
+        for (int k = 0; k < 4; ++k) { const int cc = part * 4 + k; const float a = cc < c ? a4[k] : 1.f, h = cc < c ? h4[k] : 0.f; cH = a * cH + h; cA = a * cA; } }
+    float xin[35];
+#pragma unroll
+    for (int t = 0; t < 35; ++t) { const int tok = t0 - 3 + t; xin[t] = tok >= 0 ? bf2f(proj[(size_t)(tok < 0 ? 0 : tok) * NIN + COL_CX + chl]) : 0.f; }
     float cw[4];
 #pragma unroll
     for (int j = 0; j < 4; ++j) cw[j] = p.in[I_CONVC][((size_t)l * 4 + j) * BR + chl];
     const float cbias = p.in[I_CONVCB][(size_t)l * BR + chl];
-    float ba[2], bx[2], sp[2], H[2], Ap[2];
-#pragma unroll
-    for (int e = 0; e < 2; ++e) { const int ch = hd * 64 + s + 32 * e; ba[e] = p.in[I_LRUBA][(size_t)l * BR + ch]; bx[e] = p.in[I_LRUBX][(size_t)l * BR + ch]; sp[e] = sp8[ch]; H[e] = 0.f; Ap[e] = 1.f; }
+#pragma unroll
+    for (int t = 0; t < 32; ++t) { const float xc = cw[0] * xin[t] + cw[1] * xin[t + 1] + cw[2] * xin[t + 2] + cw[3] * xin[t + 3] + cbias;
+        xcf[t * 64 + lane] = xc; xcb[t * LRU_XB_LD + lane] = (bf16)f2bf(xc); }
+    LDS_WAIT(); asm volatile("" ::: "memory");
+    bf16x8 af[4];
+#pragma unroll
+    for (int ks = 0; ks < 4; ++ks) af[ks] = *(const LAS bf16x8*)(xcb + s * LRU_XB_LD + ks * 16 + 8 * hf);
+    float av[2][16], bv[2][16];
+#pragma unroll
+    for (int e = 0; e < 2; ++e) {
+        const int ch = hd * 64 + s + 32 * e; const float ba = p.in[I_LRUBA][(size_t)l * BR + ch], bx = p.in[I_LRUBX][(size_t)l * BR + ch], sp = sp8[ch];
+        f32x16 accr, acci;
+#pragma unroll
+        for (int q = 0; q < 16; ++q) { accr[q] = 0.f; acci[q] = 0.f; }
+#pragma unroll
+        for (int ks = 0; ks < 4; ++ks) { const bf16x8 br = *(const bf16x8*)(wT + (size_t)(32 * e + s) * 64 + ks * 16 + 8 * hf), bi = *(const bf16x8*)(wT + (size_t)(64 + 32 * e + s) * 64 + ks * 16 + 8 * hf);
+            accr = __builtin_amdgcn_mfma_f32_32x32x16_bf16(af[ks], br, accr, 0, 0, 0); acci = __builtin_amdgcn_mfma_f32_32x32x16_bf16(af[ks], bi, acci, 0, 0, 0); }
+#pragma unroll
+        for (int q = 0; q < 16; ++q) { const int tt = (q & 3) + 8 * (q >> 2) + 4 * hf;
+            const float rg = sigm(accr[q] + ba), ig = sigm(acci[q] + bx);
+            const float la = -rg * sp; const float a = __expf(la); const float z = 2.0f * la;
+            const float em = z * (1.0f + z * (1.0f / 2.0f) * (1.0f + z * (1.0f / 3.0f) * (1.0f + z * 0.25f * (1.0f + z * 0.2f * (1.0f + z * (1.0f / 6.0f) * (1.0f + z * (1.0f / 7.0f)))))));
+            const float one_m = (z > -0.3f) ? -em : (1.0f - __expf(z));
+            av[e][q] = a; bv[e][q] = sqrtf(one_m) * ig * xcf[tt * 64 + s + 32 * e]; }
+        float pa = 1.f;
+#pragma unroll
+        for (int q = 0; q < 16; ++q) pa *= av[e][q];
+        pa *= __shfl_xor(pa, 32);
+        const float he = lru_scan4(av[e], bv[e], 0.f, hf, false);
+        if (hf == 0) { comp[(wave * 64 + s + 32 * e) * 2] = pa; comp[(wave * 64 + s + 32 * e) * 2 + 1] = he; }
+    }
     if (PASS2) {
-#pragma unroll
-        for (int e = 0; e < 2; ++e) { const int ch = hd * 64 + s + 32 * e; float h = 0.f;
-#pragma unroll 8
-            for (int cc = 0; cc < c; ++cc) h = lruA[(size_t)cc * BR + ch] * h + lruH[(size_t)cc * BR + ch];
-            H[e] = h; }
-    }
-    const int t00 = c * LRU_LC;
-    float xm3 = 0.f, xm2 = 0.f, xm1 = 0.f;
-    if (t00 > 0) { xm3 = bf2f(proj[(size_t)(t00 - 3) * NIN + COL_CX + chl]); xm2 = bf2f(proj[(size_t)(t00 - 2) * NIN + COL_CX + chl]); xm1 = bf2f(proj[(size_t)(t00 - 1) * NIN + COL_CX + chl]); }
-    for (int tile = 0; tile < LRU_LC / 32; ++tile) {
-        const int t0 = t00 + tile * 32;
-#pragma unroll 8
-        for (int t = 0; t < 32; ++t) { const float xv = bf2f(proj[(size_t)(t0 + t) * NIN + COL_CX + chl]);
-            const float xc = cw[0] * xm3 + cw[1] * xm2 + cw[2] * xm1 + cw[3] * xv + cbias; xm3 = xm2; xm2 = xm1; xm1 = xv;
-            xcf[t * 64 + lane] = xc; xcb[t * LRU_XB_LD + lane] = (bf16)f2bf(xc); }
+        float H = 0.f;
+#pragma unroll
+        for (int pt = 0; pt < 8; ++pt) { const float a = __shfl(cA, (lane & 7) + 8 * pt), h = __shfl(cH, (lane & 7) + 8 * pt); H = a * H + h; }
+        if (lane < 8) hin[wave * 8 + lane] = H;
+    }
+    LDS_WAIT(); __syncthreads();
+    if (!PASS2) {
+        if (wave == 0) { float A = 1.f, H = 0.f;
+#pragma unroll
+            for (int w = 0; w < NWAVES; ++w) { const float a = comp[(w * 64 + lane) * 2], h = comp[(w * 64 + lane) * 2 + 1]; H = a * H + h; A = a * A; }
+            lruA[(size_t)c * BR + chl] = A; lruH[(size_t)c * BR + chl] = H; }
+    } else {
+#pragma unroll
+        for (int e = 0; e < 2; ++e) { float H = hin[s + 32 * e];
+            for (int w = 0; w < wave; ++w) { const float a = comp[(w * 64 + s + 32 * e) * 2], h = comp[(w * 64 + s + 32 * e) * 2 + 1]; H = a * H + h; }
+            (void)lru_scan4(av[e], bv[e], H, hf, true);
+#pragma unroll
+            for (int q = 0; q < 16; ++q) { const int tt = (q & 3) + 8 * (q >> 2) + 4 * hf; xcf[tt * 64 + s + 32 * e] = bv[e][q]; } }
         LDS_WAIT(); asm volatile("" ::: "memory");
-        bf16x8 af[4];
-#pragma unroll
-        for (int ks = 0; ks < 4; ++ks) af[ks] = *(const LAS bf16x8*)(xcb + s * LRU_XB_LD + ks * 16 + 8 * hf);
-#pragma unroll
-        for (int e = 0; e < 2; ++e) {
-            f32x16 accr, acci;
-#pragma unroll
-            for (int q = 0; q < 16; ++q) { accr[q] = 0.f; acci[q] = 0.f; }
-#pragma unroll
-            for (int ks = 0; ks < 4; ++ks) { const bf16x8 br = *(const bf16x8*)(wT + (size_t)(32 * e + s) * 64 + ks * 16 + 8 * hf), bi = *(const bf16x8*)(wT + (size_t)(64 + 32 * e + s) * 64 + ks * 16 + 8 * hf);
-                accr = __builtin_amdgcn_mfma_f32_32x32x16_bf16(af[ks], br, accr, 0, 0, 0); acci = __builtin_amdgcn_mfma_f32_32x32x16_bf16(af[ks], bi, acci, 0, 0, 0); }
-            float av[16], bv[16];
-#pragma unroll
-            for (int q = 0; q < 16; ++q) { const int tt = (q & 3) + 8 * (q >> 2) + 4 * hf;
-                const float rg = sigm(accr[q] + ba[e]), ig = sigm(acci[q] + bx[e]);
-                const float la = -rg * sp[e]; const float a = __expf(la); const float z = 2.0f * la;
-                const float em = z * (1.0f + z * (1.0f / 2.0f) * (1.0f + z * (1.0f / 3.0f) * (1.0f + z * 0.25f * (1.0f + z * 0.2f * (1.0f + z * (1.0f / 6.0f) * (1.0f + z * (1.0f / 7.0f)))))));
-                const float one_m = (z > -0.3f) ? -em : (1.0f - __expf(z));
-                av[q] = a; bv[q] = sqrtf(one_m) * ig * xcf[tt * 64 + s + 32 * e]; }
-            float h = H[e];
-#pragma unroll
-            for (int j = 0; j < 4; ++j) {
-                float e0 = h;
-#pragma unroll
-                for (int q = 0; q < 4; ++q) e0 = av[4 * j + q] * e0 + bv[4 * j + q];
-                const float e0o = __shfl_xor(e0, 32);
-                float xs = hf ? e0o : h;
-#pragma unroll
-                for (int q = 0; q < 4; ++q) { xs = av[4 * j + q] * xs + bv[4 * j + q]; bv[4 * j + q] = xs; }
-                const float xo = __shfl_xor(xs, 32);
-                h = hf ? xs : xo;
-            }
-            H[e] = h;
-            if (!PASS2) { float pa = 1.f;
-#pragma unroll
-                for (int q = 0; q < 16; ++q) pa *= av[q];
-                pa *= __shfl_xor(pa, 32); Ap[e] *= pa; }
-            else {
-#pragma unroll
-                for (int q = 0; q < 16; ++q) { const int tt = (q & 3) + 8 * (q >> 2) + 4 * hf; const size_t tok = (size_t)(t0 + tt); const int ch = hd * 64 + s + 32 * e;
-                    const float gsv = bf2f(proj[tok * NIN + COL_CG + ch]);
-                    cat[tok * DM + 2 * BR + ch] = (bf16)f2bf(bv[q] * gsv); } }
-        }
-        LDS_WAIT(); asm volatile("" ::: "memory");
-    }
-    if (!PASS2 && hf == 0) {
-#pragma unroll
-        for (int e = 0; e < 2; ++e) { const int ch = hd * 64 + s + 32 * e; lruA[(size_t)c * BR + ch] = Ap[e]; lruH[(size_t)c * BR + ch] = H[e]; } }
+#pragma unroll
+        for (int i = 0; i < 4; ++i) { const int tt = i * 8 + (lane >> 3), c8 = (lane & 7) * 8; const size_t tok = (size_t)(t0 + tt);
+            const v4u gv = *(const v4u*)(proj + tok * NIN + COL_CG + hd * 64 + c8);
+            const f32x4 h0 = *(const LAS f32x4*)(xcf + tt * 64 + c8), h1 = *(const LAS f32x4*)(xcf + tt * 64 + c8 + 4);
+            v4u o; o.x = pk2(h0[0] * bflo(gv.x), h0[1] * bfhi(gv.x)); o.y = pk2(h0[2] * bflo(gv.y), h0[3] * bfhi(gv.y)); o.z = pk2(h1[0] * bflo(gv.z), h1[1] * bfhi(gv.z)); o.w = pk2(h1[2] * bflo(gv.w), h1[3] * bfhi(gv.w));
+            *(v4u*)(cat + tok * DM + 2 * BR + hd * 64 + c8) = o; }
+    }
+    LDS_WAIT(); __syncthreads();
 }
 
 constexpr int S5_X_LD = 136;
@@ -643,12 +671,18 @@
 #pragma unroll
     for (int e = 0; e < 2; ++e) { const f32x2 v = lam1[s + 32 * e]; lr[e] = v.x; li[e] = v.y; xr[e] = 0.f; xi[e] = 0.f; }
     if (PASS2) {
-#pragma unroll
-        for (int e = 0; e < 2; ++e) { const f32x2 v = lamL[s + 32 * e]; const float ar = v.x, ai = v.y; float hr = 0.f, hi = 0.f; const int pidx = s + 32 * e;
-#pragma unroll 8
-            for (int cc = 0; cc < c; ++cc) { const float ur = s5x[((size_t)cc * 32 + g) * 128 + pidx], ui = s5x[((size_t)cc * 32 + g) * 128 + 64 + pidx];
-                const float nr = ar * hr - ai * hi + ur, ni = ar * hi + ai * hr + ui; hr = nr; hi = ni; }
-            xr[e] = hr; xi[e] = hi; }
+        const f32x2 vA = lamL[s], vB = lamL[s + 32];
+        for (int cb = 0; cb < c; cb += 16) {
+            float ur[2][16], ui[2][16];
+#pragma unroll
+            for (int k = 0; k < 16; ++k) { int cc = cb + k; cc = cc < S5_NC ? cc : S5_NC - 1; const float* q = s5x + ((size_t)cc * 32 + g) * 128 + s;
+                ur[0][k] = q[0]; ur[1][k] = q[32]; ui[0][k] = q[64]; ui[1][k] = q[96]; }
+#pragma unroll
+            for (int k = 0; k < 16; ++k) { const bool on = (cb + k) < c;
+#pragma unroll
+                for (int e = 0; e < 2; ++e) { const float ar = on ? (e ? vB.x : vA.x) : 1.f, ai = on ? (e ? vB.y : vA.y) : 0.f, vr = on ? ur[e][k] : 0.f, vi = on ? ui[e][k] : 0.f;
+                    const float nr = ar * xr[e] - ai * xi[e] + vr, ni = ar * xi[e] + ai * xr[e] + vi; xr[e] = nr; xi[e] = ni; } }
+        }
     }
     bf16x8 cm[4]; float dsk = 0.f;
     if (PASS2) {
@@ -704,10 +738,10 @@
 }
 
 __device__ __forceinline__ void phase_ln(const Params& p, int l, int gw, int NGW, int lane) {
-    float* z = p.out; bf16* h = (bf16*)(p.ws + WS_H); const float* lg = p.in[I_LNG] + (size_t)l * DM; const float* lb = p.in[I_LNB] + (size_t)l * DM;
+    const float* z = (const float*)(p.ws + WS_Z); float* xo = p.out; bf16* h = (bf16*)(p.ws + WS_H); const float* lg = p.in[I_LNG] + (size_t)l * DM; const float* lb = p.in[I_LNB] + (size_t)l * DM;
     const float* adaF = (const float*)(p.ws + WS_ADAF) + (size_t)(l + 1 < DEPTH ? l + 1 : l) * NIN;
     for (int row = gw; row < SEQ; row += NGW) {
-        float* zr = z + (size_t)row * DM + 4 * lane;
+        const float* zr = z + (size_t)row * DM + 4 * lane; float* xr = xo + (size_t)row * DM + 4 * lane;
         f32x4 v[8]; float s = 0.f;
 #pragma unroll
         for (int j = 0; j < 8; ++j) { v[j] = *(const f32x4*)(zr + 256 * j); s += (v[j][0] + v[j][1]) + (v[j][2] + v[j][3]); }
@@ -721,7 +755,7 @@
         const float rstd = 1.0f / sqrtf(q * (1.0f / DM) + LN_EPS);
 #pragma unroll
         for (int j = 0; j < 8; ++j) { const int col = 4 * lane + 256 * j; const f32x4 gg = *(const f32x4*)(lg + col), bb = *(const f32x4*)(lb + col);
-            const f32x4 o = v[j] * rstd * gg + bb; *(f32x4*)(zr + 256 * j) = o;
+            const f32x4 o = v[j] * rstd * gg + bb; *(f32x4*)(xr + 256 * j) = o;
             if (l + 1 < DEPTH) { const f32x4 sh = *(const f32x4*)(adaF + col), sc = *(const f32x4*)(adaF + DM + col); const f32x4 hv = o * (sc + 1.0f) + sh;
                 v2u w; w.x = pk2(hv[0], hv[1]); w.y = pk2(hv[2], hv[3]); *(v2u*)(h + (size_t)row * DM + col) = w; } }
     }
@@ -746,47 +780,55 @@
 #define PHMASK 0x1FFF
 #endif
 #define EN(t) (((PHMASK) >> (t)) & 1)
+#ifndef REPMASK
+#define REPMASK 0
+#endif
+#define REP(t) for (int rep_ = 0; rep_ < 1 + (((REPMASK) >> (t)) & 1); ++rep_)
 #define IN(k) (lo <= (k) && (k) < hi)
-#define SEAM(k) do { if (IN(k) && IN((k) + 1)) xcd_barrier(bar); } while (0)
-    if (EN(0) && IN(0)) { IDS(); phase_p0(p, lds, gw, NGW, wave, lane); } SEAM(0);
-    if (EN(1) && IN(1)) { IDS(); phase_p1(p, lds, vcu, G, gw, NGW, tid, lane); } SEAM(1);
+#ifndef SEAMREP
+#define SEAMREP 1
+#endif
+#define SEAM(k) do { if (IN(k) && IN((k) + 1)) for (int sr_ = 0; sr_ < SEAMREP; ++sr_) xcd_barrier(bar); } while (0)
+    if (EN(0) && IN(0)) REP(0) { IDS(); phase_p0(p, lds, gw, NGW, wave, lane); } SEAM(0);
+    if (EN(1) && IN(1)) REP(1) { IDS(); phase_p1(p, lds, vcu, G, gw, NGW, tid, lane); } SEAM(1);
 #pragma unroll
     for (int l = 0; l < DEPTH; ++l) {
         const int pb = 2 + 6 * l;
-        if (EN(2) && IN(pb + 0)) { IDS();
+        if (EN(2) && IN(pb + 0)) REP(2) { IDS();
             pg8::Gemm g{(const pg8::bf16_t*)(p.ws + WS_H), (const pg8::bf16_t*)(p.ws + WS_WIN) + (size_t)l * NIN * DM, SEQ, NIN, DM}; pg8::StaticOrder S; S.init(SEQ, NIN, G, bid);
             pg8::EpiProj E{(pg8::bf16_t*)(p.ws + WS_PROJ), NIN};
             pg8::gemm_phase<pg8::EpiProj, pg8::StaticOrder, true, true>(lds, g, S, E);
         } SEAM(pb + 0);
         if (IN(pb + 1)) { IDS();
-            if (EN(3)) phase_attn(p, lds, vcu, G, tid, wave, lane);
+            if (EN(3)) REP(3) phase_attn(p, lds, vcu, G, tid, wave, lane);
             __syncthreads();
-            if (EN(4)) for (int it = gw; it < LRU_NC * 8; it += NGW) lru_item<false>(p, l, lds + wave * LRU_WAVE_LDS, it >> 3, it & 7, lane);
+            if (EN(4)) REP(4) for (int it = vcu; it < LRU_NC * 8; it += G) lru_block_item<false>(p, l, lds, it >> 3, it & 7, wave, lane);
             __syncthreads();
-            if (EN(5)) for (int it = gw; it < S5_NC * 32; it += NGW) s5_item<false>(p, l, lds + wave * S5_WAVE_LDS, it >> 5, it & 31, lane);
-            if (EN(6)) phase_mixa(p, l, vcu, G, tid);
+            if (EN(5)) REP(5) for (int it = gw; it < S5_NC * 32; it += NGW) s5_item<false>(p, l, lds + wave * S5_WAVE_LDS, it >> 5, it & 31, lane);
+            if (EN(6)) REP(6) phase_mixa(p, l, vcu, G, tid);
         } SEAM(pb + 1);
         if (IN(pb + 2)) { IDS();
-            if (EN(7)) for (int it = gw; it < S5_NC * 32; it += NGW) s5_item<true>(p, l, lds + wave * S5_WAVE_LDS, it >> 5, it & 31, lane);
+            if (EN(7)) REP(7) for (int it = gw; it < S5_NC * 32; it += NGW) s5_item<true>(p, l, lds + wave * S5_WAVE_LDS, it >> 5, it & 31, lane);
             __syncthreads();
-            if (EN(8)) for (int it = gw; it < LRU_NC * 8; it += NGW) lru_item<true>(p, l, lds + wave * LRU_WAVE_LDS, it >> 3, it & 7, lane);
-            if (EN(9)) phase_attn_combine(p, vcu, G, tid);
+            if (EN(8)) REP(8) for (int it = vcu; it < LRU_NC * 8; it += G) lru_block_item<true>(p, l, lds, it >> 3, it & 7, wave, lane);
+            if (EN(9)) REP(9) phase_attn_combine(p, vcu, G, tid);
         } SEAM(pb + 2);
-        if (EN(10) && IN(pb + 3)) { IDS();
+        if (EN(10) && IN(pb + 3)) REP(10) { IDS();
             __syncthreads();
             pg8::Gemm g{(const pg8::bf16_t*)(p.ws + WS_YG), (const pg8::bf16_t*)(p.ws + WS_WGLU) + (size_t)l * BR * BR, SEQ, BR, BR}; pg8::StaticOrder S; S.init(SEQ, BR, G, bid);
             pg8::EpiGlu E{(pg8::bf16_t*)(p.ws + WS_H) + 3 * BR, DM, (const pg8::bf16_t*)(p.ws + WS_YG), BR, (const pg8::bf16_t*)(p.ws + WS_PROJ) + COL_DG, NIN, p.in[I_S5BGLU] + (size_t)l * BR};
             pg8::gemm_phase<pg8::EpiGlu, pg8::StaticOrder, true, true>(lds, g, S, E);
         } SEAM(pb + 3);
-        if (EN(11) && IN(pb + 4)) { IDS();
+        if (EN(11) && IN(pb + 4)) REP(11) { IDS();
             pg8::Gemm g{(const pg8::bf16_t*)(p.ws + WS_H), (const pg8::bf16_t*)(p.ws + WS_WOUT) + (size_t)l * DM * DM, SEQ, DM, DM}; pg8::StaticOrder S; S.init(SEQ, DM, G, bid);
-            pg8::EpiRes E{l == 0 ? p.in[I_X] : p.out, p.out, DM, (const float*)(p.ws + WS_ADAF) + (size_t)l * NIN + 2 * DM, ALPHA};
+            pg8::EpiRes E{l == 0 ? p.in[I_X] : p.out, (float*)(p.ws + WS_Z), DM, (const float*)(p.ws + WS_ADAF) + (size_t)l * NIN + 2 * DM, ALPHA};
             pg8::gemm_phase<pg8::EpiRes, pg8::StaticOrder, true, true>(lds, g, S, E);
         } SEAM(pb + 4);
-        if (EN(12) && IN(pb + 5)) { IDS(); phase_ln(p, l, gw, NGW, lane); } SEAM(pb + 5);
+        if (EN(12) && IN(pb + 5)) REP(12) { IDS(); phase_ln(p, l, gw, NGW, lane); } SEAM(pb + 5);
     }
 #undef IN
 #undef EN
+#undef REP
 #undef IDS
 #undef SEAM
 }
```

Measured after the change: 1.032 ms. 11.8% less time.
